# Optimization experiments

Hardware: AMD Instinct MI355X
Metric: run time of the kernel (lower is better)

## Reference

```python
"""One layer of a hybrid diffusion / flow-matching backbone over latent tokens.

The layer uses parallel head groups (Hymba-style). One combined input projection
feeds two token mixers that read the same adaLN-modulated, RMS-normalised input:
  * 2-D neighbourhood attention (NATTEN style) over the 64-wide latent grid,
    min(8, ROWS) x 16 clamped window, learned 2-D relative position bias, plus
    all context keys in the same softmax;
  * bidirectional gated linear attention (GLA, chunked), with a separate
    low-rank forget gate per direction, 2-D axial rotary on q/k, and latent scans
    that start from the final context state of the same direction.
The head-group outputs are concatenated and passed through one output
projection. This is followed by a SwiGLU channel mixer. Both sub-layers use
sandwich RMSNorm and adaLN shift/scale/gate from SiLU(c). Context tokens are an
un-noised prefix that shares all layer weights, is modulated by c_ctx, and reads
only context tokens.

Inputs:  x (BATCH, SEQ, D_MODEL), c (BATCH, D_MODEL), ctx (BATCH, CTX_LEN, D_MODEL),
         c_ctx (D_MODEL,), per-layer weights with a leading DEPTH axis.
Output:  latent stream (BATCH, SEQ, D_MODEL).
"""
import jax, jax.numpy as jnp
from jax import lax
import numpy as np

D_MODEL = 1024
BATCH = 8
SEQ = 8192
DEPTH = 1

GRID_W = 64
CTX_LEN = 256

NA_HEADS = 8
NA_HEAD_DIM = 64
NA_WIN_ROWS = 8
NA_WIN_COLS = 16
NA_WIDTH = NA_HEADS * NA_HEAD_DIM

GLA_HEADS = 4
GLA_KEY_DIM = 64
GLA_VAL_DIM = 128
GLA_QK_WIDTH = GLA_HEADS * GLA_KEY_DIM
GLA_V_WIDTH = GLA_HEADS * GLA_VAL_DIM
GLA_GATE_RANK = 16
GLA_GATE_TAU = 16.0
GLA_CHUNK = 64

MIX_WIDTH = NA_WIDTH + GLA_V_WIDTH
IN_SPLITS = (NA_WIDTH, NA_WIDTH, NA_WIDTH, GLA_QK_WIDTH, GLA_QK_WIDTH,
             GLA_V_WIDTH, GLA_V_WIDTH, GLA_GATE_RANK, GLA_GATE_RANK)
IN_WIDTH = 3 * NA_WIDTH + 2 * GLA_QK_WIDTH + 2 * GLA_V_WIDTH + 2 * GLA_GATE_RANK

FFN_HIDDEN = ((8 * D_MODEL + 3 * 256 - 1) // (3 * 256)) * 256
ROPE_BASE = 10000.0
NORM_EPS = 1e-6


def rmsnorm(x, g):
    xf = x.astype(jnp.float32)
    y = xf * lax.rsqrt(jnp.mean(xf * xf, axis=-1, keepdims=True) + NORM_EPS)
    return (y * g.astype(jnp.float32)).astype(x.dtype)


def modulate(x, shift, scale):
    return x * (1 + scale) + shift


def ada_mod(cond, w_mod, b_mod):
    return jnp.split(jax.nn.silu(cond) @ w_mod + b_mod, 6, axis=-1)


def split_proj(p):
    offs = [int(o) for o in np.cumsum(IN_SPLITS)[:-1]]
    return jnp.split(p, offs, axis=-1)


def to_heads(t, n_heads):
    b, l, _ = t.shape
    return t.reshape(b, l, n_heads, -1).transpose(0, 2, 1, 3)


def from_heads(t):
    b, h, l, d = t.shape
    return t.transpose(0, 2, 1, 3).reshape(b, l, h * d)


def rope_1d(x, pos):
    half = x.shape[-1] // 2
    inv = ROPE_BASE ** (-jnp.arange(half, dtype=jnp.float32) / half)
    ang = pos.astype(jnp.float32)[:, None] * inv[None, :]
    cos, sin = jnp.cos(ang).astype(x.dtype), jnp.sin(ang).astype(x.dtype)
    x1, x2 = x[..., :half], x[..., half:]
    return jnp.concatenate([x1 * cos - x2 * sin, x1 * sin + x2 * cos], axis=-1)


def axial_rope(x):
    l = x.shape[2]
    t = jnp.arange(l)
    half = x.shape[-1] // 2
    return jnp.concatenate([rope_1d(x[..., :half], t // GRID_W),
                            rope_1d(x[..., half:], t % GRID_W)], axis=-1)


def neighbourhood_attention(q, k, v, k_ctx, v_ctx, rpb):
    """q,k,v (B,H,L,dh) latent; k_ctx,v_ctx (B,H,CTX,dh); rpb (H, 2*NA_WIN_ROWS-1, 2*NA_WIN_COLS-1).
    Each latent query attends in one softmax to its clamped kr x NA_WIN_COLS grid
    neighbourhood (keys gathered per query grid row) plus all context keys."""
    b, h, l, dh = q.shape
    rows = l // GRID_W
    kr = min(NA_WIN_ROWS, rows)
    kw = NA_WIN_COLS
    grid = lambda t: t.reshape(b, h, rows, GRID_W, dh)
    qg, kg, vg = grid(q * dh ** -0.5), grid(k), grid(v)
    cols = np.arange(GRID_W)
    col_start = np.clip(cols - kw // 2, 0, GRID_W - kw)
    col_idx = col_start[:, None] + np.arange(kw)[None, :]
    col_off = col_idx - cols[:, None] + (kw - 1)
    rpb_cols = rpb[:, :, col_off]

    def one_row(r):
        rs = jnp.clip(r - kr // 2, 0, rows - kr)
        q_r = lax.dynamic_index_in_dim(qg, r, axis=2, keepdims=False)
        k_band = lax.dynamic_slice_in_dim(kg, rs, kr, axis=2)
        v_band = lax.dynamic_slice_in_dim(vg, rs, kr, axis=2)
        k_win = k_band[:, :, :, col_idx]
        v_win = v_band[:, :, :, col_idx]
        row_off = rs + jnp.arange(kr) - r + (NA_WIN_ROWS - 1)
        bias = jnp.take(rpb_cols, row_off, axis=1).transpose(0, 2, 1, 3)
        s_loc = (jnp.einsum('bhcd,bhrcwd->bhcrw', q_r, k_win).astype(jnp.float32)
                 + bias[None].astype(jnp.float32))
        s_ctx = jnp.einsum('bhcd,bhnd->bhcn', q_r, k_ctx).astype(jnp.float32)
        s = jnp.concatenate([s_loc.reshape(b, h, GRID_W, kr * kw), s_ctx], axis=-1)
        p = jax.nn.softmax(s, axis=-1).astype(v.dtype)
        p_loc = p[..., :kr * kw].reshape(b, h, GRID_W, kr, kw)
        p_ctx = p[..., kr * kw:]
        return (jnp.einsum('bhcrw,bhrcwd->bhcd', p_loc, v_win)
                + jnp.einsum('bhcn,bhnd->bhcd', p_ctx, v_ctx))

    out = lax.map(one_row, jnp.arange(rows))
    return out.transpose(1, 2, 0, 3, 4).reshape(b, h, l, dh)


def ctx_self_attention(q, k, v):
    s = jnp.einsum('bhqd,bhkd->bhqk', q * q.shape[-1] ** -0.5, k).astype(jnp.float32)
    return jnp.einsum('bhqk,bhkd->bhqd', jax.nn.softmax(s, axis=-1).astype(v.dtype), v)


def gla_chunked(q, k, v, logg, s0):
    """Gated linear attention scan, chunk form.
    q,k,logg (B,H,L,dk); v (B,H,L,dv); s0 (B,H,dk,dv) initial state.
    S_t = diag(alpha_t) S_{t-1} + k_t^T v_t ; o_t = q_t S_t."""
    b_, h, l, _ = q.shape
    dv = v.shape[-1]
    n = l // GLA_CHUNK
    ch = lambda t: t.astype(jnp.float32).reshape(b_, h, n, GLA_CHUNK, t.shape[-1])
    q, k, v, logg = ch(q), ch(k), ch(v), ch(logg)
    bcum = jnp.cumsum(logg, axis=3)
    b_end = bcum[:, :, :, -1:, :]
    q_dec = q * jnp.exp(bcum)
    k_inv = k * jnp.exp(-bcum)
    k_end = k * jnp.exp(b_end - bcum)
    lower = jnp.tril(jnp.ones((GLA_CHUNK, GLA_CHUNK), dtype=bool))
    attn = jnp.where(lower, jnp.einsum('bhncd,bhnsd->bhncs', q_dec, k_inv), 0.0)
    o_intra = jnp.einsum('bhncs,bhnse->bhnce', attn, v)
    kv_chunk = jnp.einsum('bhncd,bhnce->bhnde', k_end, v)
    decay = jnp.exp(b_end[:, :, :, 0, :])

    def step(s, inp):
        d, kv = inp
        return d[..., None] * s + kv, s

    _, s_prev = lax.scan(step, s0.astype(jnp.float32),
                         (jnp.moveaxis(decay, 2, 0), jnp.moveaxis(kv_chunk, 2, 0)))
    s_prev = jnp.moveaxis(s_prev, 0, 2)
    o_inter = jnp.einsum('bhncd,bhnde->bhnce', q_dec, s_prev)
    return (o_intra + o_inter).reshape(b_, h, l, dv)


def gla_final_state(k, v, logg):
    k, v, logg = k.astype(jnp.float32), v.astype(jnp.float32), logg.astype(jnp.float32)
    bcum = jnp.cumsum(logg, axis=2)
    return jnp.einsum('bhtd,bhte->bhde', k * jnp.exp(bcum[:, :, -1:] - bcum), v)


def gla_output(o, r, gain):
    o = o * lax.rsqrt(jnp.mean(o * o, axis=-1, keepdims=True) + NORM_EPS)
    y = from_heads(o) * gain.astype(jnp.float32) * jax.nn.silu(r.astype(jnp.float32))
    return y.astype(r.dtype)


def project(h, w_in, wa2_f, ba_f, wa2_b, ba_b):
    na_q, na_k, na_v, gq, gk, gv, gr, af, ab = split_proj(h @ w_in)
    logf = jax.nn.log_sigmoid((af @ wa2_f + ba_f).astype(jnp.float32)) / GLA_GATE_TAU
    logb = jax.nn.log_sigmoid((ab @ wa2_b + ba_b).astype(jnp.float32)) / GLA_GATE_TAU
    return (to_heads(na_q, NA_HEADS), to_heads(na_k, NA_HEADS), to_heads(na_v, NA_HEADS),
            to_heads(gq, GLA_HEADS), to_heads(gk, GLA_HEADS), to_heads(gv, GLA_HEADS), gr,
            to_heads(logf, GLA_HEADS), to_heads(logb, GLA_HEADS))


def mixer(h, hc, w_in, na_rpb, wa2_f, ba_f, wa2_b, ba_b, gla_norm, w_out, with_ctx_out):
    nq, nk, nv, gq, gk, gv, gr, lf, lb = project(h, w_in, wa2_f, ba_f, wa2_b, ba_b)
    cnq, cnk, cnv, cgq, cgk, cgv, cgr, clf, clb = project(hc, w_in, wa2_f, ba_f, wa2_b, ba_b)
    flip = lambda t: jnp.flip(t, axis=2)
    na_out = from_heads(neighbourhood_attention(nq, nk, nv, cnk, cnv, na_rpb))
    gq = axial_rope(gq) * GLA_KEY_DIM ** -0.5
    gk = axial_rope(gk)
    s_f = gla_final_state(cgk, cgv, clf)
    s_b = gla_final_state(flip(cgk), flip(cgv), flip(clb))
    o = (gla_chunked(gq, gk, gv, lf, s_f)
         + flip(gla_chunked(flip(gq), flip(gk), flip(gv), flip(lb), s_b)))
    gla_out = gla_output(o, gr, gla_norm)
    y = jnp.concatenate([na_out, gla_out.astype(na_out.dtype)], axis=-1) @ w_out
    if not with_ctx_out:
        return y, None
    cgq = cgq * GLA_KEY_DIM ** -0.5
    zero = jnp.zeros_like(s_f)
    co = (gla_chunked(cgq, cgk, cgv, clf, zero)
          + flip(gla_chunked(flip(cgq), flip(cgk), flip(cgv), flip(clb), zero)))
    na_c = from_heads(ctx_self_attention(cnq, cnk, cnv))
    yc = jnp.concatenate([na_c, gla_output(co, cgr, gla_norm).astype(na_c.dtype)], axis=-1) @ w_out
    return y, yc


def swiglu(h, w_gate_up, w_down):
    g, u = jnp.split(h @ w_gate_up, 2, axis=-1)
    return (jax.nn.silu(g) * u) @ w_down


def setup_inputs(seed: int = 0) -> dict:
    key = jax.random.key(seed)
    ks = jax.random.split(key, 20)
    nrm = lambda k, shape, scale: jax.random.normal(k, shape, jnp.float32) * scale
    gain = lambda k, width: 1.0 + nrm(k, (DEPTH, width), 0.05)
    return {
        "x": nrm(ks[0], (BATCH, SEQ, D_MODEL), 1.0),
        "c": nrm(ks[1], (BATCH, D_MODEL), 1.0),
        "ctx": nrm(ks[2], (BATCH, CTX_LEN, D_MODEL), 1.0),
        "c_ctx": nrm(ks[3], (D_MODEL,), 1.0),
        "w_mod": nrm(ks[4], (DEPTH, D_MODEL, 6 * D_MODEL), 0.5 * D_MODEL ** -0.5),
        "b_mod": nrm(ks[5], (DEPTH, 6 * D_MODEL), 0.02),
        "norm_pre_mix": gain(ks[6], D_MODEL),
        "norm_post_mix": gain(ks[7], D_MODEL),
        "norm_pre_ffn": gain(ks[8], D_MODEL),
        "norm_post_ffn": gain(ks[9], D_MODEL),
        "w_in": nrm(ks[10], (DEPTH, D_MODEL, IN_WIDTH), D_MODEL ** -0.5),
        "na_rpb": nrm(ks[11], (DEPTH, NA_HEADS, 2 * NA_WIN_ROWS - 1, 2 * NA_WIN_COLS - 1), 0.1),
        "gla_wa2_f": nrm(ks[12], (DEPTH, GLA_GATE_RANK, GLA_QK_WIDTH), GLA_GATE_RANK ** -0.5),
        "gla_ba_f": nrm(ks[13], (DEPTH, GLA_QK_WIDTH), 0.1),
        "gla_wa2_b": nrm(ks[14], (DEPTH, GLA_GATE_RANK, GLA_QK_WIDTH), GLA_GATE_RANK ** -0.5),
        "gla_ba_b": nrm(ks[15], (DEPTH, GLA_QK_WIDTH), 0.1),
        "gla_norm": gain(ks[16], GLA_V_WIDTH),
        "w_out": nrm(ks[17], (DEPTH, MIX_WIDTH, D_MODEL), MIX_WIDTH ** -0.5),
        "w_gate_up": nrm(ks[18], (DEPTH, D_MODEL, 2 * FFN_HIDDEN), D_MODEL ** -0.5),
        "w_down": nrm(ks[19], (DEPTH, FFN_HIDDEN, D_MODEL), FFN_HIDDEN ** -0.5),
    }


def reference(x, c, ctx, c_ctx, w_mod, b_mod, norm_pre_mix, norm_post_mix, norm_pre_ffn,
              norm_post_ffn, w_in, na_rpb, gla_wa2_f, gla_ba_f, gla_wa2_b, gla_ba_b,
              gla_norm, w_out, w_gate_up, w_down):
    for i in range(DEPTH):
        last = i == DEPTH - 1
        sh1, sc1, gt1, sh2, sc2, gt2 = [m[:, None, :] for m in ada_mod(c, w_mod[i], b_mod[i])]
        csh1, csc1, cgt1, csh2, csc2, cgt2 = ada_mod(c_ctx, w_mod[i], b_mod[i])
        h = modulate(rmsnorm(x, norm_pre_mix[i]), sh1, sc1)
        hc = modulate(rmsnorm(ctx, norm_pre_mix[i]), csh1, csc1)
        y, yc = mixer(h, hc, w_in[i], na_rpb[i], gla_wa2_f[i], gla_ba_f[i], gla_wa2_b[i],
                      gla_ba_b[i], gla_norm[i], w_out[i], not last)
        x = x + gt1 * rmsnorm(y, norm_post_mix[i])
        h = modulate(rmsnorm(x, norm_pre_ffn[i]), sh2, sc2)
        x = x + gt2 * rmsnorm(swiglu(h, w_gate_up[i], w_down[i]), norm_post_ffn[i])
        if not last:
            ctx = ctx + cgt1 * rmsnorm(yc, norm_post_mix[i])
            hc = modulate(rmsnorm(ctx, norm_pre_ffn[i]), csh2, csc2)
            ctx = ctx + cgt2 * rmsnorm(swiglu(hc, w_gate_up[i], w_down[i]), norm_post_ffn[i])
    return x
```

## Files before the change

### kernel.hip

```cpp
#include <hip/hip_runtime.h>
#include <hip/hip_cooperative_groups.h>
#include <cstdio>
#include <cstdint>
namespace cg = cooperative_groups;

#ifndef MK_PER_PHASE
#define MK_PER_PHASE 0
#endif
#ifndef MK_REP_PHASE
#define MK_REP_PHASE -1
#endif
#ifndef MK_CG_SEAMS
#define MK_CG_SEAMS 0
#endif

namespace pg8 {
#define PG8_LAS __attribute__((address_space(3)))
typedef unsigned short bf16_t;
typedef short bf16x8 __attribute__((ext_vector_type(8)));
typedef float f32x4 __attribute__((ext_vector_type(4)));
typedef unsigned u32x4 __attribute__((ext_vector_type(4)));
constexpr int BM = 256, BK = 64, HALF = 128, HTB = HALF * BK * 2, STAGE_BYTES = 8 * HTB, NXCD = 8, WGM = 8;

__host__ __device__ __forceinline__ int lds_byte(int r, int c) { const int st = (r >> 4) * 2 + (c >> 5), rr = r & 15, cc = c & 31, ob = rr * 64 + cc * 2; return st * 1024 + (ob ^ (((ob >> 9) & 1) << 5)); }
__host__ __device__ __forceinline__ void stage_rc(int b, int& R, int& C) { const int st = b / 1024, sb = b % 1024, swz = sb ^ (((sb >> 9) & 1) << 5); R = (st >> 1) * 16 + swz / 64; C = (st & 1) * 32 + (swz % 64) / 2; }
__host__ __device__ __forceinline__ int perm32(int rho) { const int n = rho >> 4, i = rho & 15; return 8 * (i >> 2) + 4 * n + (i & 3); }

struct Unit { int pm, pn, kind; const char* a; const char* b; };
struct Gemm { const bf16_t* A; const bf16_t* Bt; int M, N, K; };

struct StaticOrder {
    int nM, nN, nwg, G, c, rev; const char* A; const char* Bt; size_t tstep;
    __host__ __device__ void init(const Gemm& g, int G_, int c_, int rev_ = 0) { nM = g.M / BM; nN = g.N / BM; nwg = nM * nN; G = G_; c = c_; rev = rev_; A = (const char*)g.A; Bt = (const char*)g.Bt; tstep = (size_t)BM * g.K * 2; }
    __host__ __device__ void map(int wgid, Unit& u) const {
        { const int q = nwg / NXCD, r = nwg % NXCD, xcd = wgid % NXCD, off = wgid / NXCD; wgid = (xcd < r ? xcd * (q + 1) : r * (q + 1) + (xcd - r) * q) + off; }
        const int nig = WGM * nN, gid = wgid / nig, fm = gid * WGM, gsz = (nM - fm) < WGM ? (nM - fm) : WGM;
        u.pm = fm + ((wgid % nig) % gsz); if (rev) u.pm = nM - 1 - u.pm; u.pn = (wgid % nig) / gsz; u.kind = 0; u.a = A + (size_t)u.pm * tstep; u.b = Bt + (size_t)u.pn * tstep;
    }
    __host__ __device__ bool next(int i, Unit& u) const { const long L = (long)i * G + c; if (L >= nwg) return false; map((int)L, u); return true; }
    __device__ __forceinline__ void a_ready(const Unit&) const {}
    __device__ __forceinline__ void done(const Unit&) const {}
};
struct DualOrder {
    StaticOrder o1, o2; int G, c;
    __host__ __device__ bool next(int i, Unit& u) const { const long L = (long)i * G + c; if (L >= o1.nwg + o2.nwg) return false;
        if (L < o1.nwg) o1.map((int)L, u); else { o2.map((int)(L - o1.nwg), u); u.kind = 1; } return true; }
    __device__ __forceinline__ void a_ready(const Unit&) const {}
    __device__ __forceinline__ void done(const Unit&) const {}
};

__device__ __forceinline__ unsigned cvt_pk_bf16(float lo, float hi) { unsigned r; asm volatile("v_cvt_pk_bf16_f32 %0, %1, %2" : "=v"(r) : "v"(lo), "v"(hi)); return r; }

struct EpiStore {
    static constexpr bool PERM = true, AFTER_DRAIN = false;
    bf16_t* O; int nrows;
    __device__ __forceinline__ void operator()(const f32x4 (&acc)[2][2][4][2], const Unit& u, int wr, int wc, int fr, int fq) const {
        const int row0 = u.pm * BM + wr * 64 + fr, col0 = wc * 32 + 8 * fq; bf16_t* blk = O + (size_t)u.pn * nrows * 256;
#pragma unroll
        for (int ai = 0; ai < 2; ++ai)
#pragma unroll
            for (int m = 0; m < 4; ++m) { bf16_t* rowp = blk + (size_t)(row0 + ai * HALF + m * 16) * 256 + col0;
#pragma unroll
                for (int bj = 0; bj < 2; ++bj) { const f32x4 v0 = acc[ai][bj][m][0], v1 = acc[ai][bj][m][1];
                    u32x4 w; w.x = cvt_pk_bf16(v0[0], v0[1]); w.y = cvt_pk_bf16(v0[2], v0[3]); w.z = cvt_pk_bf16(v1[0], v1[1]); w.w = cvt_pk_bf16(v1[2], v1[3]);
                    *(u32x4*)(rowp + bj * HALF) = w; } }
    }
};
struct EpiStoreBlk {
    static constexpr bool PERM = true, AFTER_DRAIN = false;
    bf16_t* O; int nrows;
    __device__ __forceinline__ void operator()(const f32x4 (&acc)[2][2][4][2], const Unit& u, int wr, int wc, int fr, int fq) const {
        const int row0 = u.pm * BM + wr * 64 + fr;
#pragma unroll
        for (int ai = 0; ai < 2; ++ai)
#pragma unroll
            for (int m = 0; m < 4; ++m) { const int r = row0 + ai * HALF + m * 16;
#pragma unroll
                for (int bj = 0; bj < 2; ++bj) { const f32x4 v0 = acc[ai][bj][m][0], v1 = acc[ai][bj][m][1];
                    u32x4 w; w.x = cvt_pk_bf16(v0[0], v0[1]); w.y = cvt_pk_bf16(v0[2], v0[3]); w.z = cvt_pk_bf16(v1[0], v1[1]); w.w = cvt_pk_bf16(v1[2], v1[3]);
                    const int g32 = u.pn * 8 + bj * 4 + wc;
                    *(u32x4*)(O + ((size_t)g32 * (nrows >> 4) + (r >> 4)) * 512 + fq * 128 + (r & 15) * 8) = w; } }
    }
};
struct EpiDual {
    static constexpr bool PERM = true, AFTER_DRAIN = false;
    EpiStore e0; EpiStoreBlk e1;
    __device__ __forceinline__ void operator()(const f32x4 (&acc)[2][2][4][2], const Unit& u, int wr, int wc, int fr, int fq) const { if (u.kind == 0) e0(acc, u, wr, wc, fr, fq); else e1(acc, u, wr, wc, fr, fq); }
};
struct EpiStoreSsq {
    static constexpr bool PERM = true, AFTER_DRAIN = false;
    bf16_t* O; int ldc; float* ssq;
    __device__ __forceinline__ void operator()(const f32x4 (&acc)[2][2][4][2], const Unit& u, int wr, int wc, int fr, int fq) const {
        const int row0 = u.pm * BM + wr * 64 + fr, col0 = u.pn * BM + wc * 32 + 8 * fq;
#pragma unroll
        for (int ai = 0; ai < 2; ++ai)
#pragma unroll
            for (int m = 0; m < 4; ++m) { const int row = row0 + ai * HALF + m * 16; bf16_t* rowp = O + (size_t)row * ldc + col0; float s = 0.f;
#pragma unroll
                for (int bj = 0; bj < 2; ++bj) { const f32x4 v0 = acc[ai][bj][m][0], v1 = acc[ai][bj][m][1];
                    s += (v0[0] * v0[0] + v0[1] * v0[1]) + (v0[2] * v0[2] + v0[3] * v0[3]) + (v1[0] * v1[0] + v1[1] * v1[1]) + (v1[2] * v1[2] + v1[3] * v1[3]);
                    u32x4 w; w.x = cvt_pk_bf16(v0[0], v0[1]); w.y = cvt_pk_bf16(v0[2], v0[3]); w.z = cvt_pk_bf16(v1[0], v1[1]); w.w = cvt_pk_bf16(v1[2], v1[3]);
                    *(u32x4*)(rowp + bj * HALF) = w; }
                s += __shfl_xor(s, 16); s += __shfl_xor(s, 32);
                if (fq == 0) ssq[(size_t)row * 16 + u.pn * 4 + wc] = s; }
    }
};
struct EpiSwiglu {
    static constexpr bool PERM = true, AFTER_DRAIN = false;
    bf16_t* O; int ldc;
    __device__ __forceinline__ void operator()(const f32x4 (&acc)[2][2][4][2], const Unit& u, int wr, int wc, int fr, int fq) const {
        const int row0 = u.pm * BM + wr * 64 + fr, col0 = u.pn * HALF + wc * 32 + 8 * fq;
#pragma unroll
        for (int ai = 0; ai < 2; ++ai)
#pragma unroll
            for (int m = 0; m < 4; ++m) { bf16_t* rowp = O + (size_t)(row0 + ai * HALF + m * 16) * ldc + col0; float a[8];
#pragma unroll
                for (int n = 0; n < 2; ++n)
#pragma unroll
                    for (int i = 0; i < 4; ++i) { const float g = acc[ai][0][m][n][i], uu = acc[ai][1][m][n][i]; a[n * 4 + i] = g * __builtin_amdgcn_rcpf(1.0f + __expf(-g)) * uu; }
                u32x4 w; w.x = cvt_pk_bf16(a[0], a[1]); w.y = cvt_pk_bf16(a[2], a[3]); w.z = cvt_pk_bf16(a[4], a[5]); w.w = cvt_pk_bf16(a[6], a[7]);
                *(u32x4*)rowp = w; }
    }
};

template <class Epi, class Sched, bool ALIGN_EPI = false, bool SP2 = false>
__device__ __forceinline__ void gemm_phase(PG8_LAS unsigned char* lds, const Gemm g, const Sched& S, const Epi& E) {
    const int tid = threadIdx.x, wid = __builtin_amdgcn_readfirstlane(tid >> 6), lane = tid & 63, wr = wid >> 2, wc = wid & 3, fr = lane & 15, fq = lane >> 4;
    const int K = g.K, nt = K / BK;
    unsigned voffA[2], voffB[2];
#pragma unroll
    for (int i = 0; i < 2; ++i) { int R, C; stage_rc(tid * 16 + i * 8192, R, C); const int Rb = Epi::PERM ? ((R & ~31) + perm32(R & 31)) : R;
        voffA[i] = (unsigned)(R * K + C) * 2u; voffB[i] = (unsigned)(Rb * K + C) * 2u; }
    const size_t kstep = (size_t)(BK * 2);
    const size_t hstep = (size_t)HALF * K * 2;
    const unsigned ldsw = (unsigned)wid * 1024u;
    const int aoff = lds_byte(wr * 64 + fr, fq * 8), boff = lds_byte(wc * 32 + fr, fq * 8);
#define PG8_SA(b, h) (((b) * 2 + (h)) * HTB)
#define PG8_SB(b, h) ((4 + (b) * 2 + (h)) * HTB)
#define PG8_STAGE(bufoff, gbase, voff) do { _Pragma("unroll") for (int _i = 0; _i < 2; ++_i) \
        __builtin_amdgcn_global_load_lds((const unsigned*)((const char*)(gbase) + (voff)[_i]), (PG8_LAS unsigned*)(lds + (bufoff) + ldsw + _i * 8192), 16, 0, 0); } while (0)
#define PG8_LDA(dst, b, h) do { _Pragma("unroll") for (int m = 0; m < 4; ++m) _Pragma("unroll") for (int k = 0; k < 2; ++k) dst[m][k] = *(const PG8_LAS bf16x8*)(lds + PG8_SA(b, h) + aoff + m * 2048 + k * 1024); } while (0)
#define PG8_LDB(dst, b, h) do { _Pragma("unroll") for (int n = 0; n < 2; ++n) _Pragma("unroll") for (int k = 0; k < 2; ++k) dst[n][k] = *(const PG8_LAS bf16x8*)(lds + PG8_SB(b, h) + boff + n * 2048 + k * 1024); } while (0)
#define PG8_MMA(ai, bj, At, Bt) do { __builtin_amdgcn_s_setprio(1); _Pragma("unroll") for (int m = 0; m < 4; ++m) _Pragma("unroll") for (int n = 0; n < 2; ++n) _Pragma("unroll") for (int k = 0; k < 2; ++k) \
        acc[ai][bj][m][n] = __builtin_amdgcn_mfma_f32_16x16x32_bf16(Bt[n][k], At[m][k], acc[ai][bj][m][n], 0, 0, 0); __builtin_amdgcn_s_setprio(0); } while (0)
#define PG8_WAIT_V(n) asm volatile("s_waitcnt vmcnt(" #n ")" ::: "memory")
#define PG8_WAIT_L(n) asm volatile("s_waitcnt lgkmcnt(" #n ")" ::: "memory")
#define PG8_BAR __builtin_amdgcn_s_barrier()
#define PG8_SCHED __builtin_amdgcn_sched_barrier(0)
    Unit cur, nxt; int ui = 0;
    if (!S.next(0, cur)) return;
    f32x4 acc[2][2][4][2];
#pragma unroll
    for (int a = 0; a < 2; ++a)
#pragma unroll
        for (int b = 0; b < 2; ++b)
#pragma unroll
            for (int m = 0; m < 4; ++m)
#pragma unroll
                for (int n = 0; n < 2; ++n) acc[a][b][m][n] = (f32x4){0.f, 0.f, 0.f, 0.f};
    bf16x8 At[4][2], B0[2][2], B1[2][2];
    const char* cA = cur.a; const char* cB = cur.b;
    S.a_ready(cur);
    if constexpr (SP2) {
        PG8_STAGE(PG8_SB(0, 0), cB, voffB); PG8_STAGE(PG8_SB(0, 1), cB + hstep, voffB); PG8_STAGE(PG8_SA(0, 0), cA, voffA); PG8_STAGE(PG8_SA(0, 1), cA + hstep, voffA);
        if (wr == 1) PG8_BAR;
        PG8_WAIT_V(2); PG8_BAR;
        PG8_STAGE(PG8_SB(1, 0), cB + kstep, voffB); PG8_STAGE(PG8_SA(1, 0), cA + kstep, voffA); PG8_STAGE(PG8_SB(1, 1), cB + hstep + kstep, voffB);
        PG8_WAIT_V(6); PG8_BAR;
    } else {
        PG8_STAGE(PG8_SB(0, 0), cB, voffB); PG8_STAGE(PG8_SA(0, 0), cA, voffA); PG8_STAGE(PG8_SB(0, 1), cB + hstep, voffB); PG8_STAGE(PG8_SA(0, 1), cA + hstep, voffA);
        if (wr == 1) PG8_BAR;
        PG8_WAIT_V(4); PG8_BAR;
        PG8_STAGE(PG8_SB(1, 0), cB + kstep, voffB); PG8_STAGE(PG8_SA(1, 0), cA + kstep, voffA); PG8_STAGE(PG8_SB(1, 1), cB + hstep + kstep, voffB);
        PG8_WAIT_V(6); PG8_BAR;
    }
    for (;;) {
        const bool has_next = S.next(ui + 1, nxt);
        const char* nA = has_next ? nxt.a : cA; const char* nB = has_next ? nxt.b : cB;
        for (int t = 0; t < nt; t += 2) {
            const bool last = (t == nt - 2);
            const char* a1 = cA + (size_t)(t + 1) * kstep;
            const char* a2 = last ? nA : cA + (size_t)(t + 2) * kstep; const char* b2 = last ? nB : cB + (size_t)(t + 2) * kstep;
            const char* a3 = a2 + kstep; const char* b3 = b2 + kstep;
            if (last && has_next) S.a_ready(nxt);
            if constexpr (SP2) {
            PG8_LDB(B0, 0, 0); PG8_LDB(B1, 0, 1); PG8_SCHED; PG8_LDA(At, 0, 0); PG8_STAGE(PG8_SA(1, 1), a1 + hstep, voffA);
            PG8_WAIT_V(8); PG8_WAIT_L(0); PG8_BAR; PG8_MMA(0, 0, At, B0); PG8_MMA(0, 1, At, B1); PG8_BAR; PG8_SCHED;
            PG8_LDA(At, 0, 1); PG8_STAGE(PG8_SB(0, 0), b2, voffB); PG8_STAGE(PG8_SB(0, 1), b2 + hstep, voffB); PG8_STAGE(PG8_SA(0, 0), a2, voffA);
            PG8_WAIT_V(8); PG8_WAIT_L(0); PG8_BAR; PG8_MMA(1, 0, At, B0); PG8_MMA(1, 1, At, B1); PG8_BAR; PG8_SCHED;
            PG8_LDB(B0, 1, 0); PG8_LDB(B1, 1, 1); PG8_SCHED; PG8_LDA(At, 1, 0); PG8_STAGE(PG8_SA(0, 1), a2 + hstep, voffA);
            PG8_WAIT_V(8); PG8_WAIT_L(0); PG8_BAR; PG8_MMA(0, 0, At, B0); PG8_MMA(0, 1, At, B1); PG8_BAR; PG8_SCHED;
            PG8_LDA(At, 1, 1); PG8_STAGE(PG8_SB(1, 0), b3, voffB); PG8_STAGE(PG8_SB(1, 1), b3 + hstep, voffB); PG8_STAGE(PG8_SA(1, 0), a3, voffA);
            PG8_WAIT_V(8); PG8_WAIT_L(0); PG8_BAR; PG8_MMA(1, 0, At, B0); PG8_MMA(1, 1, At, B1); PG8_BAR; PG8_SCHED;
            } else {
            PG8_LDB(B0, 0, 0); PG8_SCHED; PG8_LDA(At, 0, 0); PG8_STAGE(PG8_SA(1, 1), a1 + hstep, voffA);
            PG8_WAIT_L(8); PG8_BAR; PG8_WAIT_L(0); PG8_MMA(0, 0, At, B0); PG8_BAR; PG8_SCHED;
            PG8_LDB(B1, 0, 1); PG8_STAGE(PG8_SB(0, 0), b2, voffB);
            PG8_BAR; PG8_WAIT_L(0); PG8_MMA(0, 1, At, B1); PG8_BAR;
            PG8_LDA(At, 0, 1); PG8_STAGE(PG8_SA(0, 0), a2, voffA);
            PG8_BAR; PG8_WAIT_L(0); PG8_MMA(1, 0, At, B0); PG8_BAR; PG8_SCHED;
            PG8_STAGE(PG8_SB(0, 1), b2 + hstep, voffB);
            PG8_WAIT_V(6); PG8_BAR; PG8_MMA(1, 1, At, B1); PG8_BAR;
            PG8_LDB(B0, 1, 0); PG8_SCHED; PG8_LDA(At, 1, 0); PG8_STAGE(PG8_SA(0, 1), a2 + hstep, voffA);
            PG8_WAIT_L(8); PG8_BAR; PG8_WAIT_L(0); PG8_MMA(0, 0, At, B0); PG8_BAR; PG8_SCHED;
            PG8_LDB(B1, 1, 1); PG8_STAGE(PG8_SB(1, 0), b3, voffB);
            PG8_BAR; PG8_WAIT_L(0); PG8_MMA(0, 1, At, B1); PG8_BAR;
            PG8_LDA(At, 1, 1); PG8_STAGE(PG8_SA(1, 0), a3, voffA);
            PG8_BAR; PG8_WAIT_L(0); PG8_MMA(1, 0, At, B0); PG8_BAR; PG8_SCHED;
            PG8_STAGE(PG8_SB(1, 1), b3 + hstep, voffB);
            PG8_WAIT_V(6); PG8_BAR; PG8_MMA(1, 1, At, B1); PG8_BAR;
            }
        }
        if constexpr (ALIGN_EPI) { if (wr == 0) PG8_BAR; }
        if constexpr (!Epi::AFTER_DRAIN) { E(acc, cur, wr, wc, fr, fq); S.done(cur); }
        if (!has_next) break;
#pragma unroll
        for (int a = 0; a < 2; ++a)
#pragma unroll
            for (int b = 0; b < 2; ++b)
#pragma unroll
                for (int m = 0; m < 4; ++m)
#pragma unroll
                    for (int n = 0; n < 2; ++n) acc[a][b][m][n] = (f32x4){0.f, 0.f, 0.f, 0.f};
        cur = nxt; cA = nA; cB = nB; ++ui;
        if constexpr (ALIGN_EPI) { if (wr == 1) PG8_BAR; }
    }
    PG8_WAIT_V(0);
    if constexpr (!ALIGN_EPI) { if (wr == 0) PG8_BAR; }
    PG8_BAR;
#undef PG8_SA
#undef PG8_SB
#undef PG8_STAGE
#undef PG8_LDA
#undef PG8_LDB
#undef PG8_MMA
#undef PG8_WAIT_V
#undef PG8_WAIT_L
#undef PG8_BAR
#undef PG8_SCHED
}
}

typedef unsigned short bf16;
typedef short bf16x8 __attribute__((ext_vector_type(8)));
typedef float f32x4 __attribute__((ext_vector_type(4)));
typedef unsigned u32x4 __attribute__((ext_vector_type(4)));
typedef unsigned u32x2 __attribute__((ext_vector_type(2)));
#define LAS __attribute__((address_space(3)))

constexpr int NB = 8, SEQ = 8192, DM = 1024, CTXL = 256;
constexpr int MLAT = NB * SEQ, MCTX = NB * CTXL, MTOT = MLAT + MCTX;
constexpr int LDP = 2304;
constexpr int CQ = 0, CK = 512, CGQ = 1024, CGK = 1280, CGR = 1536, CAF = 2048, CAB = 2064;
__device__ __forceinline__ size_t vt_off(int row, int tok) { return ((size_t)(tok >> 5) * 64 + (row >> 4)) * 512 + ((tok >> 3) & 3) * 128 + (row & 15) * 8; }
__device__ __forceinline__ size_t p1_off(int row, int col) { return ((size_t)(col >> 8) * MTOT + row) * 256 + (col & 255); }
constexpr int FFN = 2816, NMOD = 6 * DM;
constexpr int NCH = 132;
constexpr float EPS = 1e-6f;

constexpr size_t MiB = 1u << 20;
constexpr size_t WS_CTL = 0, CTL_ZERO_BYTES = 1 * MiB;
constexpr size_t WS_MOD = 1 * MiB;
constexpr size_t WS_ROPE = 1 * MiB + 512 * 1024;
constexpr size_t WS_WMAIN = 2 * MiB;
constexpr size_t WS_WV = 7 * MiB;
constexpr size_t WS_WOUT = 9 * MiB;
constexpr size_t WS_WGU = 11 * MiB;
constexpr size_t WS_WDOWN = 22 * MiB;
constexpr size_t WS_H = 32 * MiB;
constexpr size_t WS_P1 = 164 * MiB;
constexpr size_t WS_VT = 461 * MiB;
constexpr size_t WS_KV = 593 * MiB;
constexpr size_t WS_DEC = 725 * MiB;
constexpr size_t WS_SSQ1 = 728 * MiB;
constexpr size_t WS_SSQ2 = 732 * MiB;
constexpr size_t WS_MIX = 736 * MiB;
constexpr size_t WS_Y = WS_KV;
constexpr size_t WS_ACT = WS_P1;
constexpr size_t WS_DOWN = WS_MIX;
constexpr size_t WS_X1B = 864 * MiB;
constexpr size_t WS_END = 992 * MiB;
static_assert(WS_P1 + (size_t)MTOT * LDP * 2 <= WS_VT && WS_VT + (size_t)1024 * MTOT * 2 <= WS_KV && WS_KV + (size_t)64 * NCH * 128 * 64 * 2 <= WS_DEC, "ws map");
static_assert(WS_ACT + (size_t)MLAT * FFN * 2 <= WS_KV && WS_H + (size_t)MTOT * DM * 2 <= WS_P1 && WS_MIX + (size_t)MLAT * DM * 2 <= WS_END, "ws map 2");

constexpr int LDS_BYTES = 147456;
constexpr int NTHREADS = 512;

__device__ __forceinline__ unsigned f2bf(float f) { unsigned u = __builtin_bit_cast(unsigned, f); return (u + 0x7fffu + ((u >> 16) & 1u)) >> 16; }
typedef float f32x2_t __attribute__((ext_vector_type(2)));
typedef __bf16 bf16x2_t __attribute__((ext_vector_type(2)));
__device__ __forceinline__ unsigned pk2(float lo, float hi) { const f32x2_t v = {lo, hi}; return __builtin_bit_cast(unsigned, __builtin_convertvector(v, bf16x2_t)); }
__device__ __forceinline__ float bflo(unsigned w) { return __builtin_bit_cast(float, w << 16); }
__device__ __forceinline__ float bfhi(unsigned w) { return __builtin_bit_cast(float, w & 0xffff0000u); }
__device__ __forceinline__ float wave_sum(float v) {
#pragma unroll
    for (int o = 1; o < 64; o <<= 1) v += __shfl_xor(v, o);
    return v;
}
__device__ __forceinline__ void unpack8(const u32x4 w, float (&o)[8]) { o[0] = bflo(w.x); o[1] = bfhi(w.x); o[2] = bflo(w.y); o[3] = bfhi(w.y); o[4] = bflo(w.z); o[5] = bfhi(w.z); o[6] = bflo(w.w); o[7] = bfhi(w.w); }
__device__ __forceinline__ float logsig16(float z) { return (fminf(z, 0.f) - __logf(1.0f + __expf(-fabsf(z)))) * (1.0f / 16.0f); }

#define XB_TMO      128
#define XB_XCNT(j)  (256  + 64 * (j))
#define XB_XSUB(j)  (1280 + 64 * (j))
#define XB_XGEN(j)  (2304 + 64 * (j))
#define XB_TOP      3328
#define XB_TOPGEN   3392
#define XCD_BAR_WORDS 3456
#define XB_SPIN_CAP (1u << 18)
__device__ __forceinline__ unsigned xb_ld(unsigned* p)              { return __hip_atomic_load(p, __ATOMIC_RELAXED, __HIP_MEMORY_SCOPE_AGENT); }
__device__ __forceinline__ unsigned xb_add(unsigned* p, unsigned v) { return __hip_atomic_fetch_add(p, v, __ATOMIC_RELAXED, __HIP_MEMORY_SCOPE_AGENT); }
__device__ __forceinline__ unsigned xb_xcc_id() { return (unsigned)__builtin_amdgcn_s_getreg((3 << 11) | 20) & 0xFu; }
#define XB_SPIN(cond, bar) do { unsigned _sp = 0; while (cond) { __builtin_amdgcn_s_sleep(1); \
    if ((++_sp & 255u) == 0u) { if (xb_ld(&(bar)[XB_TMO])) break; if (_sp > XB_SPIN_CAP) { atomicAdd(&(bar)[XB_TMO], 1u); break; } } } } while (0)
struct XcdBarrier { unsigned* bar; unsigned x; volatile unsigned* st; };
__device__ __forceinline__ XcdBarrier xcd_barrier_post(unsigned* bar, volatile unsigned* st) {
    XcdBarrier b; b.bar = bar; b.x = xb_xcc_id(); b.st = st;
    if (threadIdx.x == 0) (void)xb_add(&bar[XB_XCNT(b.x)], 1u);
    return b;
}
__device__ __forceinline__ void xcd_barrier_complete(unsigned* bar, unsigned x, unsigned& nloc, unsigned& nx) {
    const unsigned G = gridDim.x * gridDim.y * gridDim.z;
    unsigned sum, cnt, mine, sp = 0u;
    for (;;) {
        sum = 0u; cnt = 0u; mine = 0u;
#pragma unroll
        for (unsigned j = 0; j < 16; ++j) { const unsigned c = xb_ld(&bar[XB_XCNT(j)]); sum += c; cnt += (c > 0u) ? 1u : 0u; mine = (j == x) ? c : mine; }
        if (sum == G) break;
        __builtin_amdgcn_s_sleep(1);
        if ((++sp & 255u) == 0u) { if (xb_ld(&bar[XB_TMO])) break; if (sp > XB_SPIN_CAP) { atomicAdd(&bar[XB_TMO], 1u); break; } }
    }
    nloc = mine > 0u ? mine : 1u; nx = cnt > 0u ? cnt : 1u;
}
__device__ __forceinline__ void xcd_barrier(const XcdBarrier& b) {
    asm volatile("s_waitcnt vmcnt(0)" ::: "memory");
    __syncthreads();
    if (threadIdx.x == 0) {
        unsigned* bar = b.bar;
        __builtin_amdgcn_s_waitcnt(0);
        unsigned nloc = b.st[0], nx = b.st[1];
        if (nloc == 0u) { xcd_barrier_complete(bar, b.x, nloc, nx); b.st[0] = nloc; b.st[1] = nx; }
        const unsigned old = xb_add(&bar[XB_XSUB(b.x)], 1u);
        const unsigned gen = old / nloc;
        if (old + 1u == (gen + 1u) * nloc) {
            __builtin_amdgcn_fence(__ATOMIC_RELEASE, "agent");
            asm volatile("s_waitcnt vmcnt(0)" ::: "memory");
            const unsigned og = xb_add(&bar[XB_TOP], 1u);
            const unsigned tg = og / nx;
            if (og + 1u == (tg + 1u) * nx) xb_add(&bar[XB_TOPGEN], 1u);
            else XB_SPIN(xb_ld(&bar[XB_TOPGEN]) == tg, bar);
            __builtin_amdgcn_fence(__ATOMIC_ACQUIRE, "agent");
            xb_add(&bar[XB_XGEN(b.x)], 1u);
            asm volatile("s_waitcnt vmcnt(0)" ::: "memory");
        } else {
            XB_SPIN(xb_ld(&bar[XB_XGEN(b.x)]) == gen, bar);
            __builtin_amdgcn_fence(__ATOMIC_ACQUIRE, "agent");
            asm volatile("s_waitcnt vmcnt(0)" ::: "memory");
        }
    }
    __syncthreads();
}

struct Frame {
    unsigned char* lds;
    int tid, lane, wave, G;
    const float *x, *c, *ctx, *c_ctx, *w_mod, *b_mod, *g_pre_mix, *g_post_mix, *g_pre_ffn, *g_post_ffn, *w_in, *rpb, *wa2_f, *ba_f, *wa2_b, *ba_b, *gla_norm, *w_out, *w_gu, *w_down;
    float* out;
    float *MOD, *ROPE, *DEC, *SSQ1, *SSQ2;
    bf16 *WMAIN, *WV, *WOUT, *WGU, *WDOWN, *H, *P1, *VT, *KV, *MIX, *Y, *ACT, *DOWN, *X1B;
};

__device__ __forceinline__ void ph0_mod(const Frame& F) {
    float* S = (float*)F.lds;
    float* PART = S + 9 * 1024;
    for (int i = F.tid; i < 9 * 1024; i += NTHREADS) { const int r = i >> 10, k = i & 1023; const float v = r < 8 ? F.c[r * 1024 + k] : F.c_ctx[k]; S[i] = v / (1.0f + expf(-v)); }
    __syncthreads();
    for (int cgp = blockIdx.x; cgp < 256; cgp += F.G) {
        const int n0 = cgp * 24, cgi = F.tid % 6, ks = F.tid / 6;
        float acc[9][4];
#pragma unroll
        for (int r = 0; r < 9; ++r)
#pragma unroll
            for (int j = 0; j < 4; ++j) acc[r][j] = 0.f;
        if (ks < 85) {
            for (int k = ks; k < 1024; k += 85) { const f32x4 w = *(const f32x4*)(F.w_mod + (size_t)k * NMOD + n0 + 4 * cgi);
#pragma unroll
                for (int r = 0; r < 9; ++r) { const float s = S[r * 1024 + k]; acc[r][0] += s * w[0]; acc[r][1] += s * w[1]; acc[r][2] += s * w[2]; acc[r][3] += s * w[3]; } }
#pragma unroll
            for (int r = 0; r < 9; ++r)
#pragma unroll
                for (int j = 0; j < 4; ++j) PART[(ks * 9 + r) * 24 + cgi * 4 + j] = acc[r][j];
        }
        __syncthreads();
        if (F.tid < 216) { const int r = F.tid / 24, col = F.tid % 24; float s = 0.f; for (int k2 = 0; k2 < 85; ++k2) s += PART[(k2 * 9 + r) * 24 + col]; F.MOD[r * NMOD + n0 + col] = s + F.b_mod[n0 + col]; }
        __syncthreads();
    }
    for (int i = blockIdx.x * NTHREADS + F.tid; i < 128 * 16; i += F.G * NTHREADS) {
        const int pos = i >> 4, ii = i & 15; const float inv = (float)pow(10000.0, -(double)ii / 16.0); const float ang = (float)pos * inv;
        F.ROPE[i] = (float)cos((double)ang); F.ROPE[2048 + i] = (float)sin((double)ang);
    }
}

__device__ __forceinline__ void transpose_item(const float* W, int ldn, int k0, int nsrc0, bf16* WT, int ldk, int drow0, float* scr, int lane) {
#pragma unroll 8
    for (int i = 0; i < 32; ++i) { const int kk = 2 * i + (lane >> 5); scr[kk * 33 + (lane & 31)] = W[(size_t)(k0 + kk) * ldn + nsrc0 + (lane & 31)]; }
    __builtin_amdgcn_wave_barrier();
    const int c = lane & 7;
#pragma unroll
    for (int j = 0; j < 4; ++j) { const int n = (lane >> 3) + 8 * j; const float* s = scr + (8 * c) * 33 + n;
        u32x4 o; o.x = pk2(s[0 * 33], s[1 * 33]); o.y = pk2(s[2 * 33], s[3 * 33]); o.z = pk2(s[4 * 33], s[5 * 33]); o.w = pk2(s[6 * 33], s[7 * 33]);
        *(u32x4*)(WT + (size_t)(drow0 + n) * ldk + k0 + 8 * c) = o; }
    __builtin_amdgcn_wave_barrier();
}
constexpr int TI_MAIN = 16 * 65, TI_V = 16 * 32, TI_OUT = 16 * 32, TI_GU = 16 * 176, TI_DOWN = 44 * 32, TI_ALL = TI_MAIN + TI_V + TI_OUT + TI_GU + TI_DOWN;
__device__ __forceinline__ void transpose_dispatch(const Frame& F, int it, float* scr) {
    int r = it;
    if (r < TI_MAIN) { const int kb = r / 65, nb = r % 65, dr = nb * 32; const int sc = dr < 1024 ? dr : (dr < 1536 ? dr + 512 : dr + 1024); transpose_item(F.w_in, 3104, kb * 64, sc, F.WMAIN, DM, dr, scr, F.lane); return; } r -= TI_MAIN;
    if (r < TI_V) { const int kb = r / 32, nb = r % 32, dr = nb * 32; const int sc = dr < 512 ? dr + 1024 : dr + 1536; transpose_item(F.w_in, 3104, kb * 64, sc, F.WV, DM, dr, scr, F.lane); return; } r -= TI_V;
    if (r < TI_OUT) { const int kb = r / 32, nb = r % 32; transpose_item(F.w_out, DM, kb * 64, nb * 32, F.WOUT, DM, nb * 32, scr, F.lane); return; } r -= TI_OUT;
    if (r < TI_GU) { const int kb = r / 176, nb = r % 176, dr = nb * 32, pn = dr >> 8, jj = dr & 255; const int sc = jj < 128 ? 128 * pn + jj : FFN + 128 * pn + (jj - 128); transpose_item(F.w_gu, 2 * FFN, kb * 64, sc, F.WGU, DM, dr, scr, F.lane); return; } r -= TI_GU;
    { const int kb = r / 32, nb = r % 32; transpose_item(F.w_down, DM, kb * 64, nb * 32, F.WDOWN, FFN, nb * 32, scr, F.lane); }
}
__device__ __forceinline__ void ph2_tail_weights(const Frame& F, int nunits) {
    const int nfull = nunits % F.G, c = (int)blockIdx.x;
    const int rank = (c >= nfull) ? c - nfull : -1, nidle = F.G - nfull;
    __syncthreads();
    if (rank < 0) return;
    float* scr = (float*)(F.lds + F.wave * 16384);
    for (int it = TI_MAIN + TI_V + rank * 8 + F.wave; it < TI_ALL; it += nidle * 8) transpose_dispatch(F, it, scr);
}
__device__ __forceinline__ void ph1_rows(const Frame& F) {
    const int gw = blockIdx.x * 8 + F.wave, NGW = F.G * 8;
    int curb = -1; f32x4 cA[4], cB[4];
#pragma unroll
    for (int j = 0; j < 4; ++j) { cA[j] = (f32x4){0.f, 0.f, 0.f, 0.f}; cB[j] = cA[j]; }
    for (int row0 = gw; row0 < MTOT; row0 += 2 * NGW) {
        const int nr = (row0 + NGW < MTOT) ? 2 : 1;
        f32x4 v[2][4];
#pragma unroll
        for (int q = 0; q < 2; ++q) { const int row = (q < nr) ? row0 + q * NGW : row0; const float* src = row < MLAT ? F.x + (size_t)row * DM : F.ctx + (size_t)(row - MLAT) * DM;
#pragma unroll
            for (int j = 0; j < 4; ++j) v[q][j] = __builtin_nontemporal_load((const f32x4*)src + F.lane + 64 * j); }
#pragma unroll
        for (int q = 0; q < 2; ++q) { if (q < nr) { const int row = row0 + q * NGW; const int b = row < MLAT ? (row >> 13) : 8; float ss = 0.f;
#pragma unroll
            for (int j = 0; j < 4; ++j) ss += (v[q][j][0] * v[q][j][0] + v[q][j][1] * v[q][j][1]) + (v[q][j][2] * v[q][j][2] + v[q][j][3] * v[q][j][3]);
            if (b != curb) { curb = b;
#pragma unroll
                for (int j = 0; j < 4; ++j) { const int col = 4 * (F.lane + 64 * j); const f32x4 g = *(const f32x4*)(F.g_pre_mix + col), sh = *(const f32x4*)(F.MOD + b * NMOD + col), sc = *(const f32x4*)(F.MOD + b * NMOD + DM + col);
                    cA[j] = g * (sc + 1.0f); cB[j] = sh; } }
            const float rstd = 1.0f / sqrtf(wave_sum(ss) * (1.0f / DM) + EPS);
#pragma unroll
            for (int j = 0; j < 4; ++j) { const f32x4 o = v[q][j] * rstd * cA[j] + cB[j]; u32x2 w; w.x = pk2(o[0], o[1]); w.y = pk2(o[2], o[3]); *(u32x2*)(F.H + (size_t)row * DM + 4 * (F.lane + 64 * j)) = w; } } }
    }
    float* scr = (float*)(F.lds + F.wave * 16384);
    for (int it = gw; it < TI_MAIN + TI_V; it += NGW) transpose_dispatch(F, it, scr);
    for (int i = blockIdx.x * NTHREADS + F.tid; i < 224 * 1024 / 8; i += F.G * NTHREADS) *((u32x4*)(F.WMAIN + (size_t)2080 * DM) + i) = (u32x4){0u, 0u, 0u, 0u};
}

struct RopeCS { f32x4 c0, c1, s0, s1; };
__device__ __forceinline__ void rope_cs_issue(const float* rope, int dc, int posr, int posc, RopeCS& R) {
    const int pos = (dc >> 2) ? posc : posr, i0 = 8 * (dc & 1);
    R.c0 = *(const f32x4*)(rope + pos * 16 + i0); R.c1 = *(const f32x4*)(rope + pos * 16 + i0 + 4); R.s0 = *(const f32x4*)(rope + 2048 + pos * 16 + i0); R.s1 = *(const f32x4*)(rope + 2048 + pos * 16 + i0 + 4);
}
__device__ __forceinline__ int rope_partner(int dc) { return ((dc & 3) < 2) ? dc + 2 : dc - 2; }
__device__ __forceinline__ void rope_apply(const u32x4 mine, const u32x4 part, const RopeCS& R, int dc, bool do_rope, float (&o)[8]) {
    float a[8]; unpack8(mine, a);
    if (!do_rope) {
#pragma unroll
        for (int j = 0; j < 8; ++j) o[j] = a[j];
        return; }
    float p[8]; unpack8(part, p);
    const bool first = (dc & 3) < 2;
    const float cs[8] = {R.c0[0], R.c0[1], R.c0[2], R.c0[3], R.c1[0], R.c1[1], R.c1[2], R.c1[3]}, sn[8] = {R.s0[0], R.s0[1], R.s0[2], R.s0[3], R.s1[0], R.s1[1], R.s1[2], R.s1[3]};
#pragma unroll
    for (int j = 0; j < 8; ++j) o[j] = first ? (a[j] * cs[j] - p[j] * sn[j]) : (p[j] * sn[j] + a[j] * cs[j]);
}
__device__ __forceinline__ void stage_gate_weights(const Frame& F, u32x4* WB, float* BAS) {
    for (int e = F.tid; e < 2048; e += NTHREADS) { const int ln = e & 63, dt = (e >> 6) & 3, dirh = e >> 8, fq = ln >> 4, dd = ln & 15; const float* wa = (dirh >> 2) ? F.wa2_b : F.wa2_f; const int hh = dirh & 3;
        u32x4 v = (u32x4){0u, 0u, 0u, 0u};
        if (fq < 2) { float t[8];
#pragma unroll
            for (int jj = 0; jj < 8; ++jj) t[jj] = wa[(8 * fq + jj) * 256 + hh * 64 + 16 * dt + dd];
            v.x = pk2(t[0], t[1]); v.y = pk2(t[2], t[3]); v.z = pk2(t[4], t[5]); v.w = pk2(t[6], t[7]); }
        WB[e] = v; }
    { const int dh = F.tid >> 6, dd = F.tid & 63; BAS[F.tid] = ((dh >> 2) ? F.ba_b : F.ba_f)[(dh & 3) * 64 + dd]; }
}

__device__ __forceinline__ void gate_cum16(const bf16x8 (&a)[2][2], const bf16x8 wb, float ba, int dir, int lane, float (&r)[2][8], float& bend) {
    const int fq = lane >> 4, dl = lane & 15;
#pragma unroll
    for (int h2 = 0; h2 < 2; ++h2)
#pragma unroll
        for (int t = 0; t < 2; ++t) { const f32x4 z = __builtin_amdgcn_mfma_f32_16x16x32_bf16(a[h2][t], wb, (f32x4){0.f, 0.f, 0.f, 0.f}, 0, 0, 0);
#pragma unroll
            for (int q = 0; q < 4; ++q) r[h2][4 * t + q] = logsig16(z[q] + ba); }
    if (dir == 0) {
#pragma unroll
        for (int h2 = 0; h2 < 2; ++h2)
#pragma unroll
            for (int i = 1; i < 8; ++i) r[h2][i] += r[h2][i - 1];
    } else {
#pragma unroll
        for (int h2 = 0; h2 < 2; ++h2)
#pragma unroll
            for (int i = 6; i >= 0; --i) r[h2][i] += r[h2][i + 1];
    }
    const float T0 = dir ? r[0][0] : r[0][7], T1 = dir ? r[1][0] : r[1][7];
    float t0[4], t1[4];
#pragma unroll
    for (int k = 0; k < 4; ++k) { t0[k] = __shfl(T0, dl + 16 * k); t1[k] = __shfl(T1, dl + 16 * k); }
    const float s0 = (t0[0] + t0[1]) + (t0[2] + t0[3]), s1 = (t1[0] + t1[1]) + (t1[2] + t1[3]);
    float o0 = 0.f, o1 = 0.f;
#pragma unroll
    for (int k = 0; k < 4; ++k) { const bool in = dir ? (k > fq) : (k < fq); o0 += in ? t0[k] : 0.f; o1 += in ? t1[k] : 0.f; }
    if (dir == 0) o1 += s0; else o0 += s1;
    bend = s0 + s1;
#pragma unroll
    for (int i = 0; i < 8; ++i) { r[0][i] += o0; r[1][i] += o1; }
}

__device__ __forceinline__ void ph3_gla_kv(const Frame& F) {
    float* KF = (float*)F.lds;
    bf16* KETF = (bf16*)(KF + 64 * 68);
    bf16* KETB = KETF + 64 * 72;
    u32x4* WB = (u32x4*)(KETB + 64 * 72);
    float* BAS = (float*)(WB + 2048);
    const int tid = F.tid, lane = F.lane, w = F.wave;
    stage_gate_weights(F, WB, BAS);
    __syncthreads();
    const int c = tid >> 3, dc = tid & 7, pdc = rope_partner(dc), fr = lane & 15, fq = lane >> 4;
    auto geom = [&](int it, int& h, int& ch, int& tok0, bool& isctx, size_t& itf, size_t& itb) {
        const int n = it % NCH, bh = it / NCH; h = bh & 3; const int b = bh >> 2;
        isctx = n < 4; ch = isctx ? n : n - 4;
        tok0 = isctx ? MLAT + b * CTXL + 64 * ch : b * SEQ + 64 * ch;
        const int nb = isctx ? 3 - n : 4 + (127 - ch);
        itf = (size_t)(bh * 2) * NCH + n; itb = (size_t)(bh * 2 + 1) * NCH + nb;
    };
    const int gdir = w >> 2, gdt = w & 3, gd = 16 * gdt + fr, gkap = 8 * (fr >> 2) + (fr & 3);
    u32x4 pkm, pkp; RopeCS pcs; bf16x8 pbv[2], pga[2][2];
    auto issue_a = [&](int it) { int h, ch, tok0; bool isctx; size_t itf, itb; geom(it, h, ch, tok0, isctx, itf, itb);
        pkm = *(const u32x4*)(F.P1 + p1_off(tok0 + c, CGK + h * 64 + 8 * dc)); pkp = *(const u32x4*)(F.P1 + p1_off(tok0 + c, CGK + h * 64 + 8 * pdc));
#pragma unroll
        for (int h2 = 0; h2 < 2; ++h2)
#pragma unroll
            for (int t = 0; t < 2; ++t) pga[h2][t] = *(const bf16x8*)(F.P1 + p1_off(tok0 + 32 * h2 + gkap + 4 * t, CAF + 16 * gdir + 8 * (fq & 1)));
        rope_cs_issue(F.ROPE, dc, ch, c, pcs); };
    auto issue_c = [&](int it) { int h, ch, tok0; bool isctx; size_t itf, itb; geom(it, h, ch, tok0, isctx, itf, itb);
        pbv[0] = *(const bf16x8*)(F.VT + vt_off(512 + h * 128 + 16 * w + fr, tok0 + 8 * fq)); pbv[1] = *(const bf16x8*)(F.VT + vt_off(512 + h * 128 + 16 * w + fr, tok0 + 32 + 8 * fq)); };
    const int NIT = 32 * NCH;
    if ((int)blockIdx.x < NIT) { issue_a(blockIdx.x); issue_c(blockIdx.x); }
    for (int it = blockIdx.x; it < NIT; it += F.G) {
        int h, ch, tok0; bool isctx; size_t itf, itb; geom(it, h, ch, tok0, isctx, itf, itb);
        const int itn = (it + F.G < NIT) ? it + F.G : it;
        float gr_[2][8], bend;
        {
            float k8[8];
            rope_apply(pkm, pkp, pcs, dc, !isctx, k8);
            *(f32x4*)(KF + c * 68 + 8 * dc) = (f32x4){k8[0], k8[1], k8[2], k8[3]}; *(f32x4*)(KF + c * 68 + 8 * dc + 4) = (f32x4){k8[4], k8[5], k8[6], k8[7]};
            const bf16x8 zero = (bf16x8){0, 0, 0, 0, 0, 0, 0, 0};
            bf16x8 ga[2][2];
#pragma unroll
            for (int h2 = 0; h2 < 2; ++h2)
#pragma unroll
                for (int t = 0; t < 2; ++t) ga[h2][t] = (fq < 2) ? pga[h2][t] : zero;
            issue_a(itn);
            const bf16x8 wb = __builtin_bit_cast(bf16x8, WB[((gdir * 4 + h) * 4 + gdt) * 64 + lane]); const float ba = BAS[(gdir * 4 + h) * 64 + gd];
            gate_cum16(ga, wb, ba, gdir, lane, gr_, bend);
        }
        __syncthreads();
        {
            bf16* KET = gdir ? KETB : KETF;
#pragma unroll
            for (int h2 = 0; h2 < 2; ++h2) { float ke[8];
#pragma unroll
                for (int i = 0; i < 8; ++i) ke[i] = KF[(32 * h2 + 8 * fq + i) * 68 + gd] * __expf(bend - gr_[h2][i]);
                u32x4 o; o.x = pk2(ke[0], ke[1]); o.y = pk2(ke[2], ke[3]); o.z = pk2(ke[4], ke[5]); o.w = pk2(ke[6], ke[7]);
                *(u32x4*)(KET + gd * 72 + 32 * h2 + 8 * fq) = o; }
            if (fq == 0) F.DEC[(gdir ? itb : itf) * 64 + gd] = __expf(bend);
        }
        __syncthreads();
        {
            const bf16x8 bv0 = pbv[0], bv1 = pbv[1];
            bf16* dstf = F.KV + (itf * 128 + 16 * w + fr) * 64 + 8 * fq; bf16* dstb = F.KV + (itb * 128 + 16 * w + fr) * 64 + 8 * fq;
            const int kapr = 8 * (fr >> 2) + (fr & 3);
#pragma unroll
            for (int p = 0; p < 2; ++p) { f32x4 af_[2], ab_[2];
#pragma unroll
                for (int t = 0; t < 2; ++t) { const int row = 32 * p + kapr + 4 * t; f32x4 accf = (f32x4){0.f, 0.f, 0.f, 0.f}, accb = accf;
                    const bf16x8 af0 = *(const bf16x8*)(KETF + row * 72 + 8 * fq), af1 = *(const bf16x8*)(KETF + row * 72 + 32 + 8 * fq);
                    const bf16x8 ab0 = *(const bf16x8*)(KETB + row * 72 + 8 * fq), ab1 = *(const bf16x8*)(KETB + row * 72 + 32 + 8 * fq);
                    accf = __builtin_amdgcn_mfma_f32_16x16x32_bf16(af0, bv0, accf, 0, 0, 0); accb = __builtin_amdgcn_mfma_f32_16x16x32_bf16(ab0, bv0, accb, 0, 0, 0);
                    accf = __builtin_amdgcn_mfma_f32_16x16x32_bf16(af1, bv1, accf, 0, 0, 0); accb = __builtin_amdgcn_mfma_f32_16x16x32_bf16(ab1, bv1, accb, 0, 0, 0);
                    af_[t] = accf; ab_[t] = accb; }
                u32x4 o; o.x = pk2(af_[0][0], af_[0][1]); o.y = pk2(af_[0][2], af_[0][3]); o.z = pk2(af_[1][0], af_[1][1]); o.w = pk2(af_[1][2], af_[1][3]); *(u32x4*)(dstf + 32 * p) = o;
                o.x = pk2(ab_[0][0], ab_[0][1]); o.y = pk2(ab_[0][2], ab_[0][3]); o.z = pk2(ab_[1][0], ab_[1][1]); o.w = pk2(ab_[1][2], ab_[1][3]); *(u32x4*)(dstb + 32 * p) = o; }
            issue_c(itn);
        }
    }
    __syncthreads();
}

__device__ __forceinline__ void ph4_gla_scan(const Frame& F) {
    constexpr int UB = 12;
    for (int idx = blockIdx.x * NTHREADS + F.tid; idx < 64 * 2048; idx += F.G * NTHREADS) {
        const int seq = idx >> 11, within = idx & 2047, e = within >> 4, d = 4 * (within & 15);
        bf16* p = F.KV + ((size_t)seq * NCH * 128 + e) * 64 + d; const float* dp = F.DEC + (size_t)seq * NCH * 64 + d;
        float s0 = 0.f, s1 = 0.f, s2 = 0.f, s3 = 0.f;
        for (int n0 = 0; n0 < NCH; n0 += UB) {
            u32x2 kv[UB]; f32x4 dc[UB];
#pragma unroll
            for (int u = 0; u < UB; ++u) { kv[u] = *(const u32x2*)(p + (size_t)(n0 + u) * 128 * 64); dc[u] = *(const f32x4*)(dp + (n0 + u) * 64); }
#pragma unroll
            for (int u = 0; u < UB; ++u) {
                u32x2 o; o.x = pk2(s0, s1); o.y = pk2(s2, s3); *(u32x2*)(p + (size_t)(n0 + u) * 128 * 64) = o;
                s0 = dc[u][0] * s0 + bflo(kv[u].x); s1 = dc[u][1] * s1 + bfhi(kv[u].x); s2 = dc[u][2] * s2 + bflo(kv[u].y); s3 = dc[u][3] * s3 + bfhi(kv[u].y); }
        }
    }
}

__device__ __forceinline__ void ph5_gla_out(const Frame& F) {
    float* BCF = (float*)F.lds;
    float* BCB = BCF + 64 * 68;
    float* SS = BCB + 64 * 68;
    bf16* QDF = (bf16*)(SS + 512);
    bf16* KIF = QDF + 64 * 72;
    bf16* QDB = KIF + 64 * 72;
    bf16* KIB = QDB + 64 * 72;
    bf16* AT = KIB + 64 * 72;
    u32x4* WB = (u32x4*)(AT + 64 * 72);
    float* BAS = (float*)(WB + 2048);
    float* GN = BAS + 512;
    const int tid = F.tid, lane = F.lane, w = F.wave, fr = lane & 15, fq = lane >> 4;
    stage_gate_weights(F, WB, BAS);
    GN[tid] = F.gla_norm[tid];
    __syncthreads();
    const int c = tid >> 3, dc = tid & 7, pdc = rope_partner(dc);
    const int gdir = w >> 2, gdt = w & 3, gd = 16 * gdt + fr, gkap = 8 * (fr >> 2) + (fr & 3);
    u32x4 pqm, pqp, pkm, pkp; RopeCS pcs; u32x2 pgr[4]; bf16x8 pav[2], pasf[2], pasb[2], pga[2][2];
    auto issue_a = [&](int it) { const int j = it & 127, h = (it >> 7) & 3, b = it >> 9; const int tok0 = b * SEQ + 64 * j;
        pqm = *(const u32x4*)(F.P1 + p1_off(tok0 + c, CGQ + h * 64 + 8 * dc)); pqp = *(const u32x4*)(F.P1 + p1_off(tok0 + c, CGQ + h * 64 + 8 * pdc));
        pkm = *(const u32x4*)(F.P1 + p1_off(tok0 + c, CGK + h * 64 + 8 * dc)); pkp = *(const u32x4*)(F.P1 + p1_off(tok0 + c, CGK + h * 64 + 8 * pdc));
#pragma unroll
        for (int h2 = 0; h2 < 2; ++h2)
#pragma unroll
            for (int t = 0; t < 2; ++t) pga[h2][t] = *(const bf16x8*)(F.P1 + p1_off(tok0 + 32 * h2 + gkap + 4 * t, CAF + 16 * gdir + 8 * (fq & 1)));
        rope_cs_issue(F.ROPE, dc, j, c, pcs);
#pragma unroll
        for (int ct = 0; ct < 4; ++ct) pgr[ct] = *(const u32x2*)(F.P1 + p1_off(tok0 + 16 * ct + fr, CGR + h * 128 + 16 * w + 4 * fq)); };
    auto issue_e = [&](int it) { const int j = it & 127, h = (it >> 7) & 3, b = it >> 9; const int tok0 = b * SEQ + 64 * j;
        const int seqf = (b * 4 + h) * 2, seqb = seqf + 1;
        const bf16* vrow = F.VT + vt_off(512 + h * 128 + 16 * w + fr, tok0 + 8 * fq); const bf16* vrow1 = F.VT + vt_off(512 + h * 128 + 16 * w + fr, tok0 + 32 + 8 * fq);
        const bf16* sfp = F.KV + (((size_t)seqf * NCH + 4 + j) * 128 + 16 * w + fr) * 64 + 8 * fq;
        const bf16* sbp = F.KV + (((size_t)seqb * NCH + 4 + (127 - j)) * 128 + 16 * w + fr) * 64 + 8 * fq;
        pav[0] = *(const bf16x8*)vrow; pav[1] = *(const bf16x8*)vrow1; pasf[0] = *(const bf16x8*)sfp; pasf[1] = *(const bf16x8*)(sfp + 32); pasb[0] = *(const bf16x8*)sbp; pasb[1] = *(const bf16x8*)(sbp + 32); };
    const int NIT = NB * 4 * 128;
    if ((int)blockIdx.x < NIT) { issue_a(blockIdx.x); issue_e(blockIdx.x); }
    for (int it = blockIdx.x; it < NIT; it += F.G) {
        const int j = it & 127, h = (it >> 7) & 3, b = it >> 9;
        const int tok0 = b * SEQ + 64 * j;
        const int itn = (it + F.G < NIT) ? it + F.G : it;
        float q8[8], k8[8]; u32x2 gr[4];
        {
            rope_apply(pqm, pqp, pcs, dc, true, q8);
            rope_apply(pkm, pkp, pcs, dc, true, k8);
#pragma unroll
            for (int ct = 0; ct < 4; ++ct) gr[ct] = pgr[ct];
            const bf16x8 zero = (bf16x8){0, 0, 0, 0, 0, 0, 0, 0};
            bf16x8 ga[2][2];
#pragma unroll
            for (int h2 = 0; h2 < 2; ++h2)
#pragma unroll
                for (int t = 0; t < 2; ++t) ga[h2][t] = (fq < 2) ? pga[h2][t] : zero;
            issue_a(itn);
            const bf16x8 wb = __builtin_bit_cast(bf16x8, WB[((gdir * 4 + h) * 4 + gdt) * 64 + lane]); const float ba = BAS[(gdir * 4 + h) * 64 + gd];
            float r[2][8], bend; gate_cum16(ga, wb, ba, gdir, lane, r, bend);
            float* BC = gdir ? BCB : BCF;
#pragma unroll
            for (int h2 = 0; h2 < 2; ++h2)
#pragma unroll
                for (int i = 0; i < 8; ++i) BC[(32 * h2 + 8 * fq + i) * 68 + gd] = r[h2][i];
        }
        __syncthreads();
        {
            const f32x4 f0 = *(const f32x4*)(BCF + c * 68 + 8 * dc), f1 = *(const f32x4*)(BCF + c * 68 + 8 * dc + 4), b0 = *(const f32x4*)(BCB + c * 68 + 8 * dc), b1 = *(const f32x4*)(BCB + c * 68 + 8 * dc + 4);
            const float bf[8] = {f0[0], f0[1], f0[2], f0[3], f1[0], f1[1], f1[2], f1[3]}, bb[8] = {b0[0], b0[1], b0[2], b0[3], b1[0], b1[1], b1[2], b1[3]};
            float qf[8], kf[8], qb[8], kb[8];
#pragma unroll
            for (int i = 0; i < 8; ++i) { qf[i] = q8[i] * __expf(bf[i]) * 0.125f; kf[i] = k8[i] * __expf(-bf[i]); qb[i] = q8[i] * __expf(bb[i]) * 0.125f; kb[i] = k8[i] * __expf(-bb[i]); }
            u32x4 o;
            o.x = pk2(qf[0], qf[1]); o.y = pk2(qf[2], qf[3]); o.z = pk2(qf[4], qf[5]); o.w = pk2(qf[6], qf[7]); *(u32x4*)(QDF + c * 72 + 8 * dc) = o;
            o.x = pk2(kf[0], kf[1]); o.y = pk2(kf[2], kf[3]); o.z = pk2(kf[4], kf[5]); o.w = pk2(kf[6], kf[7]); *(u32x4*)(KIF + c * 72 + 8 * dc) = o;
            o.x = pk2(qb[0], qb[1]); o.y = pk2(qb[2], qb[3]); o.z = pk2(qb[4], qb[5]); o.w = pk2(qb[6], qb[7]); *(u32x4*)(QDB + c * 72 + 8 * dc) = o;
            o.x = pk2(kb[0], kb[1]); o.y = pk2(kb[2], kb[3]); o.z = pk2(kb[4], kb[5]); o.w = pk2(kb[6], kb[7]); *(u32x4*)(KIB + c * 72 + 8 * dc) = o;
        }
        __syncthreads();
        {
            const int ct = w & 3, sp = w >> 2;
            const bf16x8 bqf0 = *(const bf16x8*)(QDF + (16 * ct + fr) * 72 + 8 * fq), bqf1 = *(const bf16x8*)(QDF + (16 * ct + fr) * 72 + 32 + 8 * fq);
            const bf16x8 bqb0 = *(const bf16x8*)(QDB + (16 * ct + fr) * 72 + 8 * fq), bqb1 = *(const bf16x8*)(QDB + (16 * ct + fr) * 72 + 32 + 8 * fq);
#pragma unroll
            for (int t = 0; t < 2; ++t) { const int st = 2 * sp + t;
                f32x4 af = (f32x4){0.f, 0.f, 0.f, 0.f}, ab = af;
                af = __builtin_amdgcn_mfma_f32_16x16x32_bf16(*(const bf16x8*)(KIF + (16 * st + fr) * 72 + 8 * fq), bqf0, af, 0, 0, 0);
                af = __builtin_amdgcn_mfma_f32_16x16x32_bf16(*(const bf16x8*)(KIF + (16 * st + fr) * 72 + 32 + 8 * fq), bqf1, af, 0, 0, 0);
                ab = __builtin_amdgcn_mfma_f32_16x16x32_bf16(*(const bf16x8*)(KIB + (16 * st + fr) * 72 + 8 * fq), bqb0, ab, 0, 0, 0);
                ab = __builtin_amdgcn_mfma_f32_16x16x32_bf16(*(const bf16x8*)(KIB + (16 * st + fr) * 72 + 32 + 8 * fq), bqb1, ab, 0, 0, 0);
                const int cc = 16 * ct + fr, s0 = 16 * st + 4 * fq; float tt[4];
#pragma unroll
                for (int r = 0; r < 4; ++r) { const int s = s0 + r; tt[r] = (s <= cc ? af[r] : 0.f) + (s >= cc ? ab[r] : 0.f); }
                u32x2 o; o.x = pk2(tt[0], tt[1]); o.y = pk2(tt[2], tt[3]); *(u32x2*)(AT + cc * 72 + s0) = o; }
        }
        __syncthreads();
        f32x4 o4[4];
        {
#pragma unroll
            for (int ct = 0; ct < 4; ++ct) { f32x4 acc = (f32x4){0.f, 0.f, 0.f, 0.f};
#pragma unroll
                for (int ks = 0; ks < 2; ++ks) {
                    acc = __builtin_amdgcn_mfma_f32_16x16x32_bf16(pav[ks], *(const bf16x8*)(AT + (16 * ct + fr) * 72 + 32 * ks + 8 * fq), acc, 0, 0, 0);
                    acc = __builtin_amdgcn_mfma_f32_16x16x32_bf16(pasf[ks], *(const bf16x8*)(QDF + (16 * ct + fr) * 72 + 32 * ks + 8 * fq), acc, 0, 0, 0);
                    acc = __builtin_amdgcn_mfma_f32_16x16x32_bf16(pasb[ks], *(const bf16x8*)(QDB + (16 * ct + fr) * 72 + 32 * ks + 8 * fq), acc, 0, 0, 0); }
                o4[ct] = acc;
                float p = (acc[0] * acc[0] + acc[1] * acc[1]) + (acc[2] * acc[2] + acc[3] * acc[3]); p += __shfl_xor(p, 16); p += __shfl_xor(p, 32);
                if (fq == 0) SS[w * 64 + 16 * ct + fr] = p; }
            issue_e(itn);
        }
        __syncthreads();
        {
            const f32x4 gn = *(const f32x4*)(GN + h * 128 + 16 * w + 4 * fq);
#pragma unroll
            for (int ct = 0; ct < 4; ++ct) { const int cc = 16 * ct + fr; float tot = 0.f;
#pragma unroll
                for (int w2 = 0; w2 < 8; ++w2) tot += SS[w2 * 64 + cc];
                const float rs = 1.0f / sqrtf(tot * (1.0f / 128.0f) + EPS);
                const float g[4] = {bflo(gr[ct].x), bfhi(gr[ct].x), bflo(gr[ct].y), bfhi(gr[ct].y)}; float y[4];
#pragma unroll
                for (int r = 0; r < 4; ++r) y[r] = o4[ct][r] * rs * gn[r] * (g[r] * __builtin_amdgcn_rcpf(1.0f + __expf(-g[r])));
                u32x2 o; o.x = pk2(y[0], y[1]); o.y = pk2(y[2], y[3]); *(u32x2*)(F.MIX + (size_t)(tok0 + cc) * DM + 512 + h * 128 + 16 * w + 4 * fq) = o; }
        }
        __syncthreads();
    }
}

__device__ __forceinline__ void ph5_na(const Frame& F) {
    constexpr int NT = 4;
    constexpr float LOG2E = 1.4426950408889634f, QS = 0.125f * LOG2E;
    bf16* CKs = (bf16*)F.lds;
    bf16* CVs = CKs + 256 * 72;
    float* RPB = (float*)(CVs + 64 * 264);
    bf16* QSw = (bf16*)(RPB + 468) + F.wave * (4 * 16 * 64);
    const int tid = F.tid, lane = F.lane, w = F.wave, qi = lane & 15, fq = lane >> 4;
    const int j = w & 3, sub = w >> 2;
    const int c = 16 * j + qi;
    const int kc0 = (j == 0) ? 0 : (j == 1) ? 8 : (j == 2) ? 24 : 32;
    const int cs = (c - 8 < 0) ? 0 : (c - 8 > 48 ? 48 : c - 8);
    const int kap = 8 * (qi >> 2) + (qi & 3);
    unsigned cmask = 0;
#pragma unroll
    for (int e = 0; e < 8; ++e) { const int kc = kc0 + 8 * fq + e; if (kc >= cs && kc < cs + 16) cmask |= 1u << e; }
    const int dc0 = kc0 + 8 * fq - c + 15;
    int dcc[8];
#pragma unroll
    for (int e = 0; e < 8; ++e) { const int t = dc0 + e; dcc[e] = t < 0 ? 0 : (t > 30 ? 30 : t); }
    const float NEG_INF = -__builtin_inff();
    const int ipw = (1024 + F.G - 1) / F.G;
    int cur_bh = -1;
    for (int it = blockIdx.x * ipw; it < (blockIdx.x + 1) * ipw && it < 1024; ++it) {
        const int rg = it & 15, bh = it >> 4, head = bh & 7, b = bh >> 3;
        if (bh != cur_bh) {
            cur_bh = bh;
            __syncthreads();
            { const int row = tid >> 1, hf = tid & 1; const bf16* src = F.P1 + p1_off(MLAT + b * CTXL + row, CK + head * 64 + 32 * hf);
              u32x4 v0 = *(const u32x4*)src, v1 = *(const u32x4*)(src + 8), v2 = *(const u32x4*)(src + 16), v3 = *(const u32x4*)(src + 24);
              bf16* dst = CKs + row * 72 + 32 * hf; *(u32x4*)dst = v0; *(u32x4*)(dst + 8) = v1; *(u32x4*)(dst + 16) = v2; *(u32x4*)(dst + 24) = v3; }
            { const int row = tid >> 3, sg = tid & 7; const int t0 = MLAT + b * CTXL + 32 * sg;
              u32x4 v0 = *(const u32x4*)(F.VT + vt_off(head * 64 + row, t0)), v1 = *(const u32x4*)(F.VT + vt_off(head * 64 + row, t0 + 8)), v2 = *(const u32x4*)(F.VT + vt_off(head * 64 + row, t0 + 16)), v3 = *(const u32x4*)(F.VT + vt_off(head * 64 + row, t0 + 24));
              bf16* dst = CVs + row * 264 + 32 * sg; *(u32x4*)dst = v0; *(u32x4*)(dst + 8) = v1; *(u32x4*)(dst + 16) = v2; *(u32x4*)(dst + 24) = v3; }
            if (tid < 465) RPB[tid] = F.rpb[head * 465 + tid] * LOG2E;
            __syncthreads();
        }
        const int rA = 8 * rg + 4 * sub;
        {
            bf16x8 qt[NT][2];
#pragma unroll
            for (int nt = 0; nt < NT; ++nt) { const bf16* qp = F.P1 + p1_off(b * SEQ + (rA + nt) * 64 + c, CQ + head * 64 + 8 * fq); qt[nt][0] = *(const bf16x8*)qp; qt[nt][1] = *(const bf16x8*)(qp + 32); }
#pragma unroll
            for (int nt = 0; nt < NT; ++nt)
#pragma unroll
                for (int ks = 0; ks < 2; ++ks) *(bf16x8*)(QSw + (nt * 16 + qi) * 64 + 8 * ((4 * ks + fq) ^ (qi & 7))) = qt[nt][ks];
        }
        float m[NT], l[NT]; f32x4 O[4][NT];
#pragma unroll
        for (int nt = 0; nt < NT; ++nt) { m[nt] = NEG_INF; l[nt] = 0.f;
#pragma unroll
            for (int dt = 0; dt < 4; ++dt) O[dt][nt] = (f32x4){0.f, 0.f, 0.f, 0.f}; }
        auto na_tile = [&](int nt, bool local, int kr, const bf16x8 (&kf)[2][2], const bf16x8 (&vf)[4]) {
            const int r = rA + nt;
            const bf16x8 q0 = *(const bf16x8*)(QSw + (nt * 16 + qi) * 64 + 8 * (fq ^ (qi & 7))), q1 = *(const bf16x8*)(QSw + (nt * 16 + qi) * 64 + 8 * ((4 + fq) ^ (qi & 7)));
            f32x4 s0 = (f32x4){0.f, 0.f, 0.f, 0.f}, s1 = s0;
            s0 = __builtin_amdgcn_mfma_f32_16x16x32_bf16(kf[0][0], q0, s0, 0, 0, 0); s0 = __builtin_amdgcn_mfma_f32_16x16x32_bf16(kf[0][1], q1, s0, 0, 0, 0);
            s1 = __builtin_amdgcn_mfma_f32_16x16x32_bf16(kf[1][0], q0, s1, 0, 0, 0); s1 = __builtin_amdgcn_mfma_f32_16x16x32_bf16(kf[1][1], q1, s1, 0, 0, 0);
            float sc[8];
            if (local) { const float* rp = RPB + (kr - r + 7) * 31; float bias[8];
#pragma unroll
                for (int e = 0; e < 8; ++e) bias[e] = rp[dcc[e]];
#pragma unroll
                for (int e = 0; e < 8; ++e) { const float a = (e < 4) ? s0[e & 3] : s1[e & 3]; sc[e] = ((cmask >> e) & 1u) ? a * QS + bias[e] : NEG_INF; }
            } else {
#pragma unroll
                for (int e = 0; e < 8; ++e) { const float a = (e < 4) ? s0[e & 3] : s1[e & 3]; sc[e] = a * QS; }
            }
            const float lmax = fmaxf(fmaxf(fmaxf(sc[0], sc[1]), fmaxf(sc[2], sc[3])), fmaxf(fmaxf(sc[4], sc[5]), fmaxf(sc[6], sc[7])));
            if (!__all(lmax <= m[nt] + 11.0f)) {
                float mx = fmaxf(lmax, __shfl_xor(lmax, 16)); mx = fmaxf(mx, __shfl_xor(mx, 32));
                const float mn = fmaxf(m[nt], mx), alpha = __builtin_amdgcn_exp2f(m[nt] - mn); m[nt] = mn; l[nt] *= alpha;
#pragma unroll
                for (int dt = 0; dt < 4; ++dt) O[dt][nt] = O[dt][nt] * alpha; }
            const float mn = m[nt];
            float p[8], ps = 0.f;
#pragma unroll
            for (int e = 0; e < 8; ++e) { p[e] = __builtin_amdgcn_exp2f(sc[e] - mn); ps += p[e]; }
            l[nt] += ps;
            u32x4 pw; pw.x = pk2(p[0], p[1]); pw.y = pk2(p[2], p[3]); pw.z = pk2(p[4], p[5]); pw.w = pk2(p[6], p[7]);
            const bf16x8 pf = __builtin_bit_cast(bf16x8, pw);
#pragma unroll
            for (int dt = 0; dt < 4; ++dt) O[dt][nt] = __builtin_amdgcn_mfma_f32_16x16x32_bf16(vf[dt], pf, O[dt][nt], 0, 0, 0);
            __builtin_amdgcn_sched_barrier(0);
        };
#pragma unroll 1
        for (int s = 0; s < 8; ++s) {
            bf16x8 kf[2][2], vf[4];
#pragma unroll
            for (int t = 0; t < 2; ++t) { const bf16* kp = CKs + (32 * s + kap + 4 * t) * 72 + 8 * fq; kf[t][0] = *(const bf16x8*)kp; kf[t][1] = *(const bf16x8*)(kp + 32); }
#pragma unroll
            for (int dt = 0; dt < 4; ++dt) vf[dt] = *(const bf16x8*)(CVs + (dt * 16 + qi) * 264 + 32 * s + 8 * fq);
#pragma unroll
            for (int nt = 0; nt < NT; ++nt) na_tile(nt, false, 0, kf, vf);
        }
        const int rsA = (rA - 4 < 0) ? 0 : (rA - 4 > 120 ? 120 : rA - 4);
        const int rlast = rA + NT - 1; const int rsB = (rlast - 4 < 0) ? 0 : (rlast - 4 > 120 ? 120 : rlast - 4);
        const int nloc = rsB + 8 - rsA, slast = nloc - 1;
        auto na_loadk = [&](int s, bf16x8 (&kf)[2][2]) {
            const int base_tok = b * SEQ + (rsA + s) * 64 + kc0;
#pragma unroll
            for (int t = 0; t < 2; ++t) { const bf16* kp = F.P1 + p1_off(base_tok + kap + 4 * t, CK + head * 64 + 8 * fq); kf[t][0] = *(const bf16x8*)kp; kf[t][1] = *(const bf16x8*)(kp + 32); }
        };
        auto na_step = [&](int s, const bf16x8 (&kf)[2][2]) {
            const int kr = rsA + s; const int base_tok = b * SEQ + kr * 64 + kc0;
            bf16x8 vf[4];
#pragma unroll
            for (int dt = 0; dt < 4; ++dt) vf[dt] = *(const bf16x8*)(F.VT + vt_off(head * 64 + dt * 16 + qi, base_tok + 8 * fq));
#pragma unroll
            for (int nt = 0; nt < NT; ++nt) {
                const int r = rA + nt; const int rs = (r - 4 < 0) ? 0 : (r - 4 > 120 ? 120 : r - 4);
                if (kr < rs || kr >= rs + 8) continue;
                na_tile(nt, true, kr, kf, vf);
            }
        };
        bf16x8 kfA[2][2], kfB[2][2];
        na_loadk(0, kfA);
        for (int s = 0; s < slast; s += 2) {
            na_loadk(s + 1, kfB);
            na_step(s, kfA);
            na_loadk((s + 2 < slast) ? s + 2 : slast, kfA);
            na_step(s + 1, kfB);
        }
        if (nloc & 1) na_step(slast, kfA);
#pragma unroll
        for (int nt = 0; nt < NT; ++nt) { float lt = l[nt]; lt += __shfl_xor(lt, 16); lt += __shfl_xor(lt, 32); const float inv = 1.0f / lt;
            bf16* op = F.MIX + (size_t)(b * SEQ + (rA + nt) * 64 + c) * DM + head * 64 + 4 * fq;
#pragma unroll
            for (int dt = 0; dt < 4; ++dt) { const f32x4 o = O[dt][nt] * inv; u32x2 ow; ow.x = pk2(o[0], o[1]); ow.y = pk2(o[2], o[3]); *(u32x2*)(op + 16 * dt) = ow; } }
    }
    __syncthreads();
}

__device__ __forceinline__ void ph7_mid(const Frame& F) {
    const int gw = blockIdx.x * 8 + F.wave, NGW = F.G * 8;
    int curb = -1; f32x4 c1[4], cA[4], cB[4];
#pragma unroll
    for (int j = 0; j < 4; ++j) { c1[j] = (f32x4){0.f, 0.f, 0.f, 0.f}; cA[j] = c1[j]; cB[j] = c1[j]; }
    for (int row0 = gw; row0 < MLAT; row0 += 2 * NGW) {
        const int nr = (row0 + NGW < MLAT) ? 2 : 1;
        f32x4 v[2][4]; u32x2 yw[2][4]; float sqp[2];
#pragma unroll
        for (int q = 0; q < 2; ++q) { const int row = (q < nr) ? row0 + q * NGW : row0;
#pragma unroll
            for (int j = 0; j < 4; ++j) { v[q][j] = __builtin_nontemporal_load((const f32x4*)(F.x + (size_t)row * DM) + F.lane + 64 * j); yw[q][j] = *((const u32x2*)(F.Y + (size_t)row * DM) + F.lane + 64 * j); }
            sqp[q] = F.lane < 16 ? F.SSQ1[(size_t)row * 16 + F.lane] : 0.f; }
#pragma unroll
        for (int q = 0; q < 2; ++q) { if (q < nr) { const int row = row0 + q * NGW; const int b = row >> 13;
            const float sq1 = wave_sum(sqp[q]);
            if (b != curb) { curb = b;
#pragma unroll
                for (int j = 0; j < 4; ++j) { const int col = 4 * (F.lane + 64 * j); const float* mb = F.MOD + b * NMOD;
                    c1[j] = *(const f32x4*)(mb + 2 * DM + col) * *(const f32x4*)(F.g_post_mix + col);
                    cA[j] = *(const f32x4*)(F.g_pre_ffn + col) * (*(const f32x4*)(mb + 4 * DM + col) + 1.0f); cB[j] = *(const f32x4*)(mb + 3 * DM + col); } }
            const float rstd1 = 1.0f / sqrtf(sq1 * (1.0f / DM) + EPS);
            float ss = 0.f;
#pragma unroll
            for (int j = 0; j < 4; ++j) { const f32x4 y = (f32x4){bflo(yw[q][j].x), bfhi(yw[q][j].x), bflo(yw[q][j].y), bfhi(yw[q][j].y)}; v[q][j] = v[q][j] + c1[j] * (y * rstd1);
                ss += (v[q][j][0] * v[q][j][0] + v[q][j][1] * v[q][j][1]) + (v[q][j][2] * v[q][j][2] + v[q][j][3] * v[q][j][3]);
                u32x2 xw; xw.x = pk2(v[q][j][0], v[q][j][1]); xw.y = pk2(v[q][j][2], v[q][j][3]); *(u32x2*)(F.X1B + (size_t)row * DM + 4 * (F.lane + 64 * j)) = xw; }
            const float rstd2 = 1.0f / sqrtf(wave_sum(ss) * (1.0f / DM) + EPS);
#pragma unroll
            for (int j = 0; j < 4; ++j) { const f32x4 o = v[q][j] * rstd2 * cA[j] + cB[j]; u32x2 wv; wv.x = pk2(o[0], o[1]); wv.y = pk2(o[2], o[3]); *(u32x2*)(F.H + (size_t)row * DM + 4 * (F.lane + 64 * j)) = wv; } } }
    }
}
__device__ __forceinline__ void ph10_final(const Frame& F) {
    const int gw = blockIdx.x * 8 + F.wave, NGW = F.G * 8;
    int curb = -1; f32x4 c2[4];
#pragma unroll
    for (int j = 0; j < 4; ++j) c2[j] = (f32x4){0.f, 0.f, 0.f, 0.f};
    for (int row0 = gw; row0 < MLAT; row0 += 2 * NGW) {
        const int nr = (row0 + NGW < MLAT) ? 2 : 1;
        u32x2 xw[2][4], dw[2][4]; float sp2[2];
#pragma unroll
        for (int q = 0; q < 2; ++q) { const int row = (q < nr) ? row0 + q * NGW : row0;
#pragma unroll
            for (int j = 0; j < 4; ++j) { xw[q][j] = *((const u32x2*)(F.X1B + (size_t)row * DM) + F.lane + 64 * j); dw[q][j] = *((const u32x2*)(F.DOWN + (size_t)row * DM) + F.lane + 64 * j); }
            sp2[q] = F.lane < 16 ? F.SSQ2[(size_t)row * 16 + F.lane] : 0.f; }
#pragma unroll
        for (int q = 0; q < 2; ++q) { if (q < nr) { const int row = row0 + q * NGW; const int b = row >> 13;
            const float sq2 = wave_sum(sp2[q]);
            if (b != curb) { curb = b;
#pragma unroll
                for (int j = 0; j < 4; ++j) { const int col = 4 * (F.lane + 64 * j); const float* mb = F.MOD + b * NMOD; c2[j] = *(const f32x4*)(mb + 5 * DM + col) * *(const f32x4*)(F.g_post_ffn + col); } }
            const float rstd2 = 1.0f / sqrtf(sq2 * (1.0f / DM) + EPS);
#pragma unroll
            for (int j = 0; j < 4; ++j) { const f32x4 x1 = (f32x4){bflo(xw[q][j].x), bfhi(xw[q][j].x), bflo(xw[q][j].y), bfhi(xw[q][j].y)}, d = (f32x4){bflo(dw[q][j].x), bfhi(dw[q][j].x), bflo(dw[q][j].y), bfhi(dw[q][j].y)};
                const f32x4 o = x1 + c2[j] * (d * rstd2); __builtin_nontemporal_store(o, (f32x4*)(F.out + (size_t)row * DM) + F.lane + 64 * j); } } }
    }
}

struct Args { const float* in[20]; float* out; unsigned char* ws; int ph_lo, ph_hi; };
constexpr int NPHASES = 11;

__global__ void __launch_bounds__(NTHREADS, 2) mk_fwd(Args args) {
    extern __shared__ __attribute__((aligned(16))) unsigned char lds[];
    cg::grid_group grid = cg::this_grid();
    Frame F;
    F.lds = lds; F.tid = threadIdx.x; F.lane = F.tid & 63; F.wave = __builtin_amdgcn_readfirstlane(F.tid >> 6); F.G = gridDim.x;
    F.x = args.in[0]; F.c = args.in[1]; F.ctx = args.in[2]; F.c_ctx = args.in[3]; F.w_mod = args.in[4]; F.b_mod = args.in[5]; F.g_pre_mix = args.in[6]; F.g_post_mix = args.in[7];
    F.g_pre_ffn = args.in[8]; F.g_post_ffn = args.in[9]; F.w_in = args.in[10]; F.rpb = args.in[11]; F.wa2_f = args.in[12]; F.ba_f = args.in[13]; F.wa2_b = args.in[14]; F.ba_b = args.in[15];
    F.gla_norm = args.in[16]; F.w_out = args.in[17]; F.w_gu = args.in[18]; F.w_down = args.in[19]; F.out = args.out;
    unsigned char* ws = args.ws;
    F.MOD = (float*)(ws + WS_MOD); F.ROPE = (float*)(ws + WS_ROPE); F.DEC = (float*)(ws + WS_DEC); F.SSQ1 = (float*)(ws + WS_SSQ1); F.SSQ2 = (float*)(ws + WS_SSQ2);
    F.WMAIN = (bf16*)(ws + WS_WMAIN); F.WV = (bf16*)(ws + WS_WV); F.WOUT = (bf16*)(ws + WS_WOUT); F.WGU = (bf16*)(ws + WS_WGU); F.WDOWN = (bf16*)(ws + WS_WDOWN);
    F.H = (bf16*)(ws + WS_H); F.P1 = (bf16*)(ws + WS_P1); F.VT = (bf16*)(ws + WS_VT); F.KV = (bf16*)(ws + WS_KV); F.MIX = (bf16*)(ws + WS_MIX); F.Y = (bf16*)(ws + WS_Y); F.ACT = (bf16*)(ws + WS_ACT); F.DOWN = (bf16*)(ws + WS_DOWN); F.X1B = (bf16*)(ws + WS_X1B);
    PG8_LAS unsigned char* glds = (PG8_LAS unsigned char*)lds;
    const int lo = args.ph_lo, hi = args.ph_hi;
    volatile unsigned* MISC = (volatile unsigned*)(lds + LDS_BYTES - 128);
    if (F.tid < 32) MISC[F.tid] = 0u;
    __syncthreads();
    XcdBarrier xbar = xcd_barrier_post((unsigned*)(ws + WS_CTL) + 4096, MISC + 8);
#define IN(k) (lo <= (k) && (k) < hi)
#define REP(k) ((MK_REP_PHASE == (k)) ? 2 : 1)
#define SEAM(k) do { if (IN(k) && IN((k) + 1)) { if ((k) < MK_CG_SEAMS) grid.sync(); else xcd_barrier(xbar); } } while (0)

    if (IN(0)) for (int rep = 0; rep < REP(0); ++rep) ph0_mod(F);
    SEAM(0);
    if (IN(1)) for (int rep = 0; rep < REP(1); ++rep) ph1_rows(F);
    SEAM(1);
    if (IN(2)) for (int rep = 0; rep < REP(2); ++rep) {
        pg8::Gemm g1{F.H, F.WMAIN, MTOT, LDP, DM}, g2{F.WV, F.H, 1024, MTOT, DM};
        pg8::DualOrder S; S.o1.init(g1, F.G, (int)blockIdx.x); S.o2.init(g2, F.G, (int)blockIdx.x); S.G = F.G; S.c = (int)blockIdx.x;
        pg8::EpiDual E{pg8::EpiStore{F.P1, MTOT}, pg8::EpiStoreBlk{F.VT, 1024}};
        pg8::gemm_phase<pg8::EpiDual, pg8::DualOrder, true, true>(glds, g1, S, E);
        ph2_tail_weights(F, S.o1.nwg + S.o2.nwg);
    }
    SEAM(2);
    if (IN(3)) { for (int rep = 0; rep < REP(3); ++rep) ph3_gla_kv(F); for (int rep = 0; rep < REP(11); ++rep) ph5_na(F); }
    SEAM(3);
    if (IN(4)) ph4_gla_scan(F);
    if (MK_REP_PHASE == 4) { xcd_barrier(xbar); ph3_gla_kv(F); xcd_barrier(xbar); ph4_gla_scan(F); }
    SEAM(4);
    if (IN(5)) { for (int rep = 0; rep < REP(5); ++rep) ph5_gla_out(F); }
    SEAM(5);
    if (IN(6)) for (int rep = 0; rep < REP(6); ++rep) { pg8::Gemm g{F.MIX, F.WOUT, MLAT, DM, DM}; pg8::StaticOrder S; S.init(g, F.G, (int)blockIdx.x); pg8::EpiStoreSsq E{F.Y, DM, F.SSQ1};
        pg8::gemm_phase<pg8::EpiStoreSsq, pg8::StaticOrder, true, true>(glds, g, S, E); }
    SEAM(6);
    if (IN(7)) for (int rep = 0; rep < REP(7); ++rep) ph7_mid(F);
    SEAM(7);
    if (IN(8)) for (int rep = 0; rep < REP(8); ++rep) { pg8::Gemm g{F.H, F.WGU, MLAT, 2 * FFN, DM}; pg8::StaticOrder S; S.init(g, F.G, (int)blockIdx.x); pg8::EpiSwiglu E{F.ACT, FFN};
        pg8::gemm_phase<pg8::EpiSwiglu, pg8::StaticOrder, true, true>(glds, g, S, E); }
    SEAM(8);
    if (IN(9)) for (int rep = 0; rep < REP(9); ++rep) { pg8::Gemm g{F.ACT, F.WDOWN, MLAT, DM, FFN}; pg8::StaticOrder S; S.init(g, F.G, (int)blockIdx.x, 1); pg8::EpiStoreSsq E{F.DOWN, DM, F.SSQ2};
        pg8::gemm_phase<pg8::EpiStoreSsq, pg8::StaticOrder, true, true>(glds, g, S, E); }
    SEAM(9);
    if (IN(10)) for (int rep = 0; rep < REP(10); ++rep) ph10_final(F);
#undef IN
#undef SEAM
#undef REP
}

extern "C" void kernel_launch(void* const* d_in, const int* in_sizes, int n_in, void* d_out, int out_size, void* d_ws, size_t ws_size, hipStream_t stream) {
    static int grid = 0;
    if (grid == 0) {
        if (n_in != 20 || in_sizes[0] != MLAT * DM || out_size != MLAT * DM || ws_size < WS_END) { fprintf(stderr, "kernel_launch: unexpected shapes (n_in %d, in0 %d, out %d, ws %zu)\n", n_in, n_in > 0 ? in_sizes[0] : -1, out_size, ws_size); grid = -1; return; }
        int dev = 0, cus = 0, per_cu = 0;
        if (hipGetDevice(&dev) != hipSuccess || hipDeviceGetAttribute(&cus, hipDeviceAttributeMultiprocessorCount, dev) != hipSuccess) { fprintf(stderr, "kernel_launch: device query failed\n"); grid = -1; return; }
        if (hipFuncSetAttribute((const void*)mk_fwd, hipFuncAttributeMaxDynamicSharedMemorySize, LDS_BYTES) != hipSuccess) { fprintf(stderr, "kernel_launch: hipFuncSetAttribute failed\n"); grid = -1; return; }
        if (hipOccupancyMaxActiveBlocksPerMultiprocessor(&per_cu, (const void*)mk_fwd, NTHREADS, LDS_BYTES) != hipSuccess || per_cu < 1) { fprintf(stderr, "kernel_launch: occupancy query says %d blocks per CU\n", per_cu); (void)hipGetLastError(); grid = -1; return; }
        grid = cus;
    }
    if (grid < 0) return;
    if (hipMemsetAsync((char*)d_ws + WS_CTL, 0, CTL_ZERO_BYTES, stream) != hipSuccess) { fprintf(stderr, "kernel_launch: hipMemsetAsync failed\n"); return; }
    Args a{};
    for (int i = 0; i < 20; ++i) a.in[i] = (const float*)d_in[i];
    a.out = (float*)d_out; a.ws = (unsigned char*)d_ws;
#if MK_PER_PHASE
    for (int p = 0; p < NPHASES; ++p) { a.ph_lo = p; a.ph_hi = p + 1; void* kargs[] = {&a};
        hipError_t e = hipLaunchCooperativeKernel((const void*)mk_fwd, dim3(grid), dim3(NTHREADS), kargs, LDS_BYTES, stream);
        if (e != hipSuccess) { fprintf(stderr, "kernel_launch: launch of phase %d failed: %s\n", p, hipGetErrorString(e)); break; } }
#else
    a.ph_lo = 0; a.ph_hi = NPHASES; void* kargs[] = {&a};
    hipError_t e = hipLaunchCooperativeKernel((const void*)mk_fwd, dim3(grid), dim3(NTHREADS), kargs, LDS_BYTES, stream);
    if (e != hipSuccess) fprintf(stderr, "kernel_launch: cooperative launch failed: %s (grid %d)\n", hipGetErrorString(e), grid);
#endif
}
```

Before: 2.057 ms.

## Fold log2e scaling into weights, cache modulation vectors in LDS, drop SSQ epilogues

Several unrelated micro-optimisations in the fused persistent kernel. Gate and SwiGLU weights are pre-scaled by log2(e) or ln2 during transposition so exp2/log2 intrinsics can replace expf/logf. Gate weight tables and rope tables are built once by idle blocks into global scratch rather than per block. Per-batch adaLN coefficients are staged in LDS. GEMM epilogues no longer compute partial sum-of-squares; the norm consumers recompute them from the bf16 outputs. Also includes a faster gate prefix-sum shuffle, an rsq intrinsic, and unrolled w_mod loads, with some risk from the approximate intrinsics and changed rounding.

```diff
diff --git a/kernel.hip b/kernel.hip
--- a/kernel.hip
+++ b/kernel.hip
@@ -87,6 +87,21 @@
     EpiStore e0; EpiStoreBlk e1;
     __device__ __forceinline__ void operator()(const f32x4 (&acc)[2][2][4][2], const Unit& u, int wr, int wc, int fr, int fq) const { if (u.kind == 0) e0(acc, u, wr, wc, fr, fq); else e1(acc, u, wr, wc, fr, fq); }
 };
+struct EpiStoreRM {
+    static constexpr bool PERM = true, AFTER_DRAIN = false;
+    bf16_t* O; int ldc;
+    __device__ __forceinline__ void operator()(const f32x4 (&acc)[2][2][4][2], const Unit& u, int wr, int wc, int fr, int fq) const {
+        const int row0 = u.pm * BM + wr * 64 + fr, col0 = u.pn * BM + wc * 32 + 8 * fq;
+#pragma unroll
+        for (int ai = 0; ai < 2; ++ai)
+#pragma unroll
+            for (int m = 0; m < 4; ++m) { const int row = row0 + ai * HALF + m * 16; bf16_t* rowp = O + (size_t)row * ldc + col0;
+#pragma unroll
+                for (int bj = 0; bj < 2; ++bj) { const f32x4 v0 = acc[ai][bj][m][0], v1 = acc[ai][bj][m][1];
+                    u32x4 w; w.x = cvt_pk_bf16(v0[0], v0[1]); w.y = cvt_pk_bf16(v0[2], v0[3]); w.z = cvt_pk_bf16(v1[0], v1[1]); w.w = cvt_pk_bf16(v1[2], v1[3]);
+                    *(u32x4*)(rowp + bj * HALF) = w; } }
+    }
+};
 struct EpiStoreSsq {
     static constexpr bool PERM = true, AFTER_DRAIN = false;
     bf16_t* O; int ldc; float* ssq;
@@ -117,7 +132,7 @@
 #pragma unroll
                 for (int n = 0; n < 2; ++n)
 #pragma unroll
-                    for (int i = 0; i < 4; ++i) { const float g = acc[ai][0][m][n][i], uu = acc[ai][1][m][n][i]; a[n * 4 + i] = g * __builtin_amdgcn_rcpf(1.0f + __expf(-g)) * uu; }
+                    for (int i = 0; i < 4; ++i) { const float g = acc[ai][0][m][n][i], uu = acc[ai][1][m][n][i]; a[n * 4 + i] = (g * uu) * __builtin_amdgcn_rcpf(1.0f + __builtin_amdgcn_exp2f(-g)); }
                 u32x4 w; w.x = cvt_pk_bf16(a[0], a[1]); w.y = cvt_pk_bf16(a[2], a[3]); w.z = cvt_pk_bf16(a[4], a[5]); w.w = cvt_pk_bf16(a[6], a[7]);
                 *(u32x4*)rowp = w; }
     }
@@ -278,8 +293,8 @@
 constexpr size_t WS_Y = WS_KV;
 constexpr size_t WS_ACT = WS_P1;
 constexpr size_t WS_DOWN = WS_MIX;
-constexpr size_t WS_X1B = 864 * MiB;
-constexpr size_t WS_END = 992 * MiB;
+constexpr size_t WS_X1B = 869 * MiB + 8448;
+constexpr size_t WS_END = 998 * MiB;
 static_assert(WS_P1 + (size_t)MTOT * LDP * 2 <= WS_VT && WS_VT + (size_t)1024 * MTOT * 2 <= WS_KV && WS_KV + (size_t)64 * NCH * 128 * 64 * 2 <= WS_DEC, "ws map");
 static_assert(WS_ACT + (size_t)MLAT * FFN * 2 <= WS_KV && WS_H + (size_t)MTOT * DM * 2 <= WS_P1 && WS_MIX + (size_t)MLAT * DM * 2 <= WS_END, "ws map 2");
 
@@ -298,7 +313,7 @@
     return v;
 }
 __device__ __forceinline__ void unpack8(const u32x4 w, float (&o)[8]) { o[0] = bflo(w.x); o[1] = bfhi(w.x); o[2] = bflo(w.y); o[3] = bfhi(w.y); o[4] = bflo(w.z); o[5] = bfhi(w.z); o[6] = bflo(w.w); o[7] = bfhi(w.w); }
-__device__ __forceinline__ float logsig16(float z) { return (fminf(z, 0.f) - __logf(1.0f + __expf(-fabsf(z)))) * (1.0f / 16.0f); }
+__device__ __forceinline__ float logsig16(float z) { return (fminf(z, 0.f) - __builtin_amdgcn_logf(1.0f + __builtin_amdgcn_exp2f(-fabsf(z)))) * (1.0f / 16.0f); }
 
 #define XB_TMO      128
 #define XB_XCNT(j)  (256  + 64 * (j))
@@ -373,7 +388,7 @@
 __device__ __forceinline__ void ph0_mod(const Frame& F) {
     float* S = (float*)F.lds;
     float* PART = S + 9 * 1024;
-    for (int i = F.tid; i < 9 * 1024; i += NTHREADS) { const int r = i >> 10, k = i & 1023; const float v = r < 8 ? F.c[r * 1024 + k] : F.c_ctx[k]; S[i] = v / (1.0f + expf(-v)); }
+    for (int i = F.tid; i < 9 * 1024; i += NTHREADS) { const int r = i >> 10, k = i & 1023; const float v = r < 8 ? F.c[r * 1024 + k] : F.c_ctx[k]; S[i] = v * __builtin_amdgcn_rcpf(1.0f + __expf(-v)); }
     __syncthreads();
     for (int cgp = blockIdx.x; cgp < 256; cgp += F.G) {
         const int n0 = cgp * 24, cgi = F.tid % 6, ks = F.tid / 6;
@@ -383,7 +398,11 @@
 #pragma unroll
             for (int j = 0; j < 4; ++j) acc[r][j] = 0.f;
         if (ks < 85) {
-            for (int k = ks; k < 1024; k += 85) { const f32x4 w = *(const f32x4*)(F.w_mod + (size_t)k * NMOD + n0 + 4 * cgi);
+            f32x4 wv[13];
+#pragma unroll
+            for (int i = 0; i < 13; ++i) { const int k = ks + 85 * i; wv[i] = (k < 1024) ? *(const f32x4*)(F.w_mod + (size_t)k * NMOD + n0 + 4 * cgi) : (f32x4){0.f, 0.f, 0.f, 0.f}; }
+#pragma unroll
+            for (int i = 0; i < 13; ++i) { const int k = (ks + 85 * i < 1024) ? ks + 85 * i : 1023; const f32x4 w = wv[i];
 #pragma unroll
                 for (int r = 0; r < 9; ++r) { const float s = S[r * 1024 + k]; acc[r][0] += s * w[0]; acc[r][1] += s * w[1]; acc[r][2] += s * w[2]; acc[r][3] += s * w[3]; } }
 #pragma unroll
@@ -395,15 +414,11 @@
         if (F.tid < 216) { const int r = F.tid / 24, col = F.tid % 24; float s = 0.f; for (int k2 = 0; k2 < 85; ++k2) s += PART[(k2 * 9 + r) * 24 + col]; F.MOD[r * NMOD + n0 + col] = s + F.b_mod[n0 + col]; }
         __syncthreads();
     }
-    for (int i = blockIdx.x * NTHREADS + F.tid; i < 128 * 16; i += F.G * NTHREADS) {
-        const int pos = i >> 4, ii = i & 15; const float inv = (float)pow(10000.0, -(double)ii / 16.0); const float ang = (float)pos * inv;
-        F.ROPE[i] = (float)cos((double)ang); F.ROPE[2048 + i] = (float)sin((double)ang);
-    }
-}
-
-__device__ __forceinline__ void transpose_item(const float* W, int ldn, int k0, int nsrc0, bf16* WT, int ldk, int drow0, float* scr, int lane) {
-#pragma unroll 8
-    for (int i = 0; i < 32; ++i) { const int kk = 2 * i + (lane >> 5); scr[kk * 33 + (lane & 31)] = W[(size_t)(k0 + kk) * ldn + nsrc0 + (lane & 31)]; }
+}
+
+__device__ __forceinline__ void transpose_item(const float* W, int ldn, int k0, int nsrc0, bf16* WT, int ldk, int drow0, float* scr, int lane, float scale = 1.0f) {
+#pragma unroll
+    for (int i = 0; i < 32; ++i) { const int kk = 2 * i + (lane >> 5); scr[kk * 33 + (lane & 31)] = W[(size_t)(k0 + kk) * ldn + nsrc0 + (lane & 31)] * scale; }
     __builtin_amdgcn_wave_barrier();
     const int c = lane & 7;
 #pragma unroll
@@ -415,11 +430,28 @@
 constexpr int TI_MAIN = 16 * 65, TI_V = 16 * 32, TI_OUT = 16 * 32, TI_GU = 16 * 176, TI_DOWN = 44 * 32, TI_ALL = TI_MAIN + TI_V + TI_OUT + TI_GU + TI_DOWN;
 __device__ __forceinline__ void transpose_dispatch(const Frame& F, int it, float* scr) {
     int r = it;
-    if (r < TI_MAIN) { const int kb = r / 65, nb = r % 65, dr = nb * 32; const int sc = dr < 1024 ? dr : (dr < 1536 ? dr + 512 : dr + 1024); transpose_item(F.w_in, 3104, kb * 64, sc, F.WMAIN, DM, dr, scr, F.lane); return; } r -= TI_MAIN;
+    if (r < TI_MAIN) { const int kb = r / 65, nb = r % 65, dr = nb * 32; const int sc = dr < 1024 ? dr : (dr < 1536 ? dr + 512 : dr + 1024); transpose_item(F.w_in, 3104, kb * 64, sc, F.WMAIN, DM, dr, scr, F.lane, (dr >= CGR && dr < CAF) ? 1.4426950408889634f : 1.0f); return; } r -= TI_MAIN;
     if (r < TI_V) { const int kb = r / 32, nb = r % 32, dr = nb * 32; const int sc = dr < 512 ? dr + 1024 : dr + 1536; transpose_item(F.w_in, 3104, kb * 64, sc, F.WV, DM, dr, scr, F.lane); return; } r -= TI_V;
     if (r < TI_OUT) { const int kb = r / 32, nb = r % 32; transpose_item(F.w_out, DM, kb * 64, nb * 32, F.WOUT, DM, nb * 32, scr, F.lane); return; } r -= TI_OUT;
-    if (r < TI_GU) { const int kb = r / 176, nb = r % 176, dr = nb * 32, pn = dr >> 8, jj = dr & 255; const int sc = jj < 128 ? 128 * pn + jj : FFN + 128 * pn + (jj - 128); transpose_item(F.w_gu, 2 * FFN, kb * 64, sc, F.WGU, DM, dr, scr, F.lane); return; } r -= TI_GU;
+    if (r < TI_GU) { const int kb = r / 176, nb = r % 176, dr = nb * 32, pn = dr >> 8, jj = dr & 255; const int sc = jj < 128 ? 128 * pn + jj : FFN + 128 * pn + (jj - 128); transpose_item(F.w_gu, 2 * FFN, kb * 64, sc, F.WGU, DM, dr, scr, F.lane, jj < 128 ? 1.4426950408889634f : 0.6931471805599453f); return; } r -= TI_GU;
     { const int kb = r / 32, nb = r % 32; transpose_item(F.w_down, DM, kb * 64, nb * 32, F.WDOWN, FFN, nb * 32, scr, F.lane); }
+}
+__device__ __forceinline__ u32x4* gate_wb_global(const Frame& F) { return (u32x4*)((unsigned char*)F.ROPE + 65536); }
+__device__ __forceinline__ float* gate_bias_global(const Frame& F) { return (float*)((unsigned char*)F.ROPE + 65536 + 32768); }
+__device__ __forceinline__ void build_small_tables(const Frame& F, int rank, int nidle) {
+    for (int t = rank; t < 9; t += nidle) {
+        if (t < 4) { const int i = t * NTHREADS + F.tid;
+            const int pos = i >> 4, ii = i & 15; const float inv = (float)pow(10000.0, -(double)ii / 16.0); const float ang = (float)pos * inv;
+            F.ROPE[i] = (float)cos((double)ang); F.ROPE[2048 + i] = (float)sin((double)ang);
+        } else if (t < 8) { const int e = (t - 4) * NTHREADS + F.tid; const int ln = e & 63, dt = (e >> 6) & 3, dirh = e >> 8, fq = ln >> 4, dd = ln & 15; const float* wa = (dirh >> 2) ? F.wa2_b : F.wa2_f; const int hh = dirh & 3;
+            u32x4 v = (u32x4){0u, 0u, 0u, 0u};
+            if (fq < 2) { float tt[8];
+#pragma unroll
+                for (int jj = 0; jj < 8; ++jj) tt[jj] = wa[(8 * fq + jj) * 256 + hh * 64 + 16 * dt + dd] * 1.4426950408889634f;
+                v.x = pk2(tt[0], tt[1]); v.y = pk2(tt[2], tt[3]); v.z = pk2(tt[4], tt[5]); v.w = pk2(tt[6], tt[7]); }
+            gate_wb_global(F)[e] = v;
+        } else { const int dh = F.tid >> 6, dd = F.tid & 63; gate_bias_global(F)[F.tid] = ((dh >> 2) ? F.ba_b : F.ba_f)[(dh & 3) * 64 + dd] * 1.4426950408889634f; }
+    }
 }
 __device__ __forceinline__ void ph2_tail_weights(const Frame& F, int nunits) {
     const int nfull = nunits % F.G, c = (int)blockIdx.x;
@@ -428,9 +460,17 @@
     if (rank < 0) return;
     float* scr = (float*)(F.lds + F.wave * 16384);
     for (int it = TI_MAIN + TI_V + rank * 8 + F.wave; it < TI_ALL; it += nidle * 8) transpose_dispatch(F, it, scr);
+    build_small_tables(F, rank, nidle);
 }
 __device__ __forceinline__ void ph1_rows(const Frame& F) {
     const int gw = blockIdx.x * 8 + F.wave, NGW = F.G * 8;
+    float* CA = (float*)F.lds; float* CB = CA + 9 * DM;
+    { f32x4 m0[5], m1[5], gp[5];
+#pragma unroll
+      for (int k = 0; k < 5; ++k) { int i4 = F.tid + k * NTHREADS; i4 = i4 < 9 * 256 ? i4 : 0; const int bb = i4 >> 8, col = 4 * (i4 & 255); m0[k] = *(const f32x4*)(F.MOD + bb * NMOD + col); m1[k] = *(const f32x4*)(F.MOD + bb * NMOD + DM + col); gp[k] = *(const f32x4*)(F.g_pre_mix + col); }
+#pragma unroll
+      for (int k = 0; k < 5; ++k) { const int i4 = F.tid + k * NTHREADS; if (i4 < 9 * 256) { *(f32x4*)(CA + 4 * i4) = gp[k] * (m1[k] + 1.0f); *(f32x4*)(CB + 4 * i4) = m0[k]; } } }
+    __syncthreads();
     int curb = -1; f32x4 cA[4], cB[4];
 #pragma unroll
     for (int j = 0; j < 4; ++j) { cA[j] = (f32x4){0.f, 0.f, 0.f, 0.f}; cB[j] = cA[j]; }
@@ -447,12 +487,12 @@
             for (int j = 0; j < 4; ++j) ss += (v[q][j][0] * v[q][j][0] + v[q][j][1] * v[q][j][1]) + (v[q][j][2] * v[q][j][2] + v[q][j][3] * v[q][j][3]);
             if (b != curb) { curb = b;
 #pragma unroll
-                for (int j = 0; j < 4; ++j) { const int col = 4 * (F.lane + 64 * j); const f32x4 g = *(const f32x4*)(F.g_pre_mix + col), sh = *(const f32x4*)(F.MOD + b * NMOD + col), sc = *(const f32x4*)(F.MOD + b * NMOD + DM + col);
-                    cA[j] = g * (sc + 1.0f); cB[j] = sh; } }
-            const float rstd = 1.0f / sqrtf(wave_sum(ss) * (1.0f / DM) + EPS);
+                for (int j = 0; j < 4; ++j) { const int o = b * DM + 4 * (F.lane + 64 * j); cA[j] = *(const f32x4*)(CA + o); cB[j] = *(const f32x4*)(CB + o); } }
+            const float rstd = __builtin_amdgcn_rsqf(wave_sum(ss) * (1.0f / DM) + EPS);
 #pragma unroll
             for (int j = 0; j < 4; ++j) { const f32x4 o = v[q][j] * rstd * cA[j] + cB[j]; u32x2 w; w.x = pk2(o[0], o[1]); w.y = pk2(o[2], o[3]); *(u32x2*)(F.H + (size_t)row * DM + 4 * (F.lane + 64 * j)) = w; } } }
     }
+    __syncthreads();
     float* scr = (float*)(F.lds + F.wave * 16384);
     for (int it = gw; it < TI_MAIN + TI_V; it += NGW) transpose_dispatch(F, it, scr);
     for (int i = blockIdx.x * NTHREADS + F.tid; i < 224 * 1024 / 8; i += F.G * NTHREADS) *((u32x4*)(F.WMAIN + (size_t)2080 * DM) + i) = (u32x4){0u, 0u, 0u, 0u};
@@ -471,30 +511,32 @@
         for (int j = 0; j < 8; ++j) o[j] = a[j];
         return; }
     float p[8]; unpack8(part, p);
-    const bool first = (dc & 3) < 2;
+    const float sg = ((dc & 3) < 2) ? -1.0f : 1.0f;
     const float cs[8] = {R.c0[0], R.c0[1], R.c0[2], R.c0[3], R.c1[0], R.c1[1], R.c1[2], R.c1[3]}, sn[8] = {R.s0[0], R.s0[1], R.s0[2], R.s0[3], R.s1[0], R.s1[1], R.s1[2], R.s1[3]};
 #pragma unroll
-    for (int j = 0; j < 8; ++j) o[j] = first ? (a[j] * cs[j] - p[j] * sn[j]) : (p[j] * sn[j] + a[j] * cs[j]);
+    for (int j = 0; j < 8; ++j) o[j] = __builtin_fmaf(p[j], sn[j] * sg, a[j] * cs[j]);
 }
 __device__ __forceinline__ void stage_gate_weights(const Frame& F, u32x4* WB, float* BAS) {
-    for (int e = F.tid; e < 2048; e += NTHREADS) { const int ln = e & 63, dt = (e >> 6) & 3, dirh = e >> 8, fq = ln >> 4, dd = ln & 15; const float* wa = (dirh >> 2) ? F.wa2_b : F.wa2_f; const int hh = dirh & 3;
-        u32x4 v = (u32x4){0u, 0u, 0u, 0u};
-        if (fq < 2) { float t[8];
-#pragma unroll
-            for (int jj = 0; jj < 8; ++jj) t[jj] = wa[(8 * fq + jj) * 256 + hh * 64 + 16 * dt + dd];
-            v.x = pk2(t[0], t[1]); v.y = pk2(t[2], t[3]); v.z = pk2(t[4], t[5]); v.w = pk2(t[6], t[7]); }
-        WB[e] = v; }
-    { const int dh = F.tid >> 6, dd = F.tid & 63; BAS[F.tid] = ((dh >> 2) ? F.ba_b : F.ba_f)[(dh & 3) * 64 + dd]; }
-}
-
-__device__ __forceinline__ void gate_cum16(const bf16x8 (&a)[2][2], const bf16x8 wb, float ba, int dir, int lane, float (&r)[2][8], float& bend) {
-    const int fq = lane >> 4, dl = lane & 15;
+    const u32x4* WBG = gate_wb_global(F);
+#pragma unroll
+    for (int k = 0; k < 2048 / NTHREADS; ++k) WB[F.tid + k * NTHREADS] = WBG[F.tid + k * NTHREADS];
+    BAS[F.tid] = gate_bias_global(F)[F.tid];
+}
+
+__device__ __forceinline__ void gate_mfma4(const bf16x8 (&a)[2][2], const bf16x8 wb, f32x4 (&z)[2][2]) {
 #pragma unroll
     for (int h2 = 0; h2 < 2; ++h2)
 #pragma unroll
-        for (int t = 0; t < 2; ++t) { const f32x4 z = __builtin_amdgcn_mfma_f32_16x16x32_bf16(a[h2][t], wb, (f32x4){0.f, 0.f, 0.f, 0.f}, 0, 0, 0);
-#pragma unroll
-            for (int q = 0; q < 4; ++q) r[h2][4 * t + q] = logsig16(z[q] + ba); }
+        for (int t = 0; t < 2; ++t) z[h2][t] = __builtin_amdgcn_mfma_f32_16x16x32_bf16(a[h2][t], wb, (f32x4){0.f, 0.f, 0.f, 0.f}, 0, 0, 0);
+}
+__device__ __forceinline__ void gate_cum16(const f32x4 (&z)[2][2], float ba, int dir, int lane, float (&r)[2][8], float& bend) {
+    const int fq = lane >> 4;
+#pragma unroll
+    for (int h2 = 0; h2 < 2; ++h2)
+#pragma unroll
+        for (int t = 0; t < 2; ++t)
+#pragma unroll
+            for (int q = 0; q < 4; ++q) r[h2][4 * t + q] = logsig16(z[h2][t][q] + ba);
     if (dir == 0) {
 #pragma unroll
         for (int h2 = 0; h2 < 2; ++h2)
@@ -507,13 +549,13 @@
             for (int i = 6; i >= 0; --i) r[h2][i] += r[h2][i + 1];
     }
     const float T0 = dir ? r[0][0] : r[0][7], T1 = dir ? r[1][0] : r[1][7];
-    float t0[4], t1[4];
-#pragma unroll
-    for (int k = 0; k < 4; ++k) { t0[k] = __shfl(T0, dl + 16 * k); t1[k] = __shfl(T1, dl + 16 * k); }
-    const float s0 = (t0[0] + t0[1]) + (t0[2] + t0[3]), s1 = (t1[0] + t1[1]) + (t1[2] + t1[3]);
-    float o0 = 0.f, o1 = 0.f;
-#pragma unroll
-    for (int k = 0; k < 4; ++k) { const bool in = dir ? (k > fq) : (k < fq); o0 += in ? t0[k] : 0.f; o1 += in ? t1[k] : 0.f; }
+    const float a0 = __shfl_xor(T0, 16), a1 = __shfl_xor(T1, 16);
+    const float p0 = T0 + a0, p1 = T1 + a1;
+    const float q0 = __shfl_xor(p0, 32), q1 = __shfl_xor(p1, 32);
+    const float s0 = p0 + q0, s1 = p1 + q1;
+    const bool lo1 = (fq & 1) != 0, lo2 = (fq & 2) != 0;
+    float o0 = dir ? ((lo1 ? 0.f : a0) + (lo2 ? 0.f : q0)) : ((lo1 ? a0 : 0.f) + (lo2 ? q0 : 0.f));
+    float o1 = dir ? ((lo1 ? 0.f : a1) + (lo2 ? 0.f : q1)) : ((lo1 ? a1 : 0.f) + (lo2 ? q1 : 0.f));
     if (dir == 0) o1 += s0; else o0 += s1;
     bend = s0 + s1;
 #pragma unroll
@@ -526,9 +568,8 @@
     bf16* KETB = KETF + 64 * 72;
     u32x4* WB = (u32x4*)(KETB + 64 * 72);
     float* BAS = (float*)(WB + 2048);
+    float* RT = BAS + 512;
     const int tid = F.tid, lane = F.lane, w = F.wave;
-    stage_gate_weights(F, WB, BAS);
-    __syncthreads();
     const int c = tid >> 3, dc = tid & 7, pdc = rope_partner(dc), fr = lane & 15, fq = lane >> 4;
     auto geom = [&](int it, int& h, int& ch, int& tok0, bool& isctx, size_t& itf, size_t& itb) {
         const int n = it % NCH, bh = it / NCH; h = bh & 3; const int b = bh >> 2;
@@ -538,35 +579,41 @@
         itf = (size_t)(bh * 2) * NCH + n; itb = (size_t)(bh * 2 + 1) * NCH + nb;
     };
     const int gdir = w >> 2, gdt = w & 3, gd = 16 * gdt + fr, gkap = 8 * (fr >> 2) + (fr & 3);
-    u32x4 pkm, pkp; RopeCS pcs; bf16x8 pbv[2], pga[2][2];
+    u32x4 pkm, pkp; bf16x8 pbv[2], pga[2][2];
+    const unsigned okm = (unsigned)(p1_off(c, CGK + 8 * dc) * 2), okp = (unsigned)(p1_off(c, CGK + 8 * pdc) * 2), oga = (unsigned)(p1_off(gkap, CAF + 16 * gdir + 8 * (fq & 1)) * 2);
+    const unsigned ovt = (unsigned)((w * 512 + fq * 128 + fr * 8) * 2), okv = (unsigned)(((16 * w + fr) * 64 + 8 * fq) * 2);
+    const char* P1c = (const char*)F.P1; const char* VTc = (const char*)F.VT; char* KVc = (char*)F.KV;
     auto issue_a = [&](int it) { int h, ch, tok0; bool isctx; size_t itf, itb; geom(it, h, ch, tok0, isctx, itf, itb);
-        pkm = *(const u32x4*)(F.P1 + p1_off(tok0 + c, CGK + h * 64 + 8 * dc)); pkp = *(const u32x4*)(F.P1 + p1_off(tok0 + c, CGK + h * 64 + 8 * pdc));
+        const char* bk = P1c + ((size_t)tok0 * 256 + h * 64) * 2;
+        pkm = *(const u32x4*)(bk + okm); pkp = *(const u32x4*)(bk + okp);
+        const char* ba = P1c + (size_t)tok0 * 512;
 #pragma unroll
         for (int h2 = 0; h2 < 2; ++h2)
 #pragma unroll
-            for (int t = 0; t < 2; ++t) pga[h2][t] = *(const bf16x8*)(F.P1 + p1_off(tok0 + 32 * h2 + gkap + 4 * t, CAF + 16 * gdir + 8 * (fq & 1)));
-        rope_cs_issue(F.ROPE, dc, ch, c, pcs); };
+            for (int t = 0; t < 2; ++t) pga[h2][t] = *(const bf16x8*)(ba + (h2 * 32 + t * 4) * 512 + oga);
+        };
     auto issue_c = [&](int it) { int h, ch, tok0; bool isctx; size_t itf, itb; geom(it, h, ch, tok0, isctx, itf, itb);
-        pbv[0] = *(const bf16x8*)(F.VT + vt_off(512 + h * 128 + 16 * w + fr, tok0 + 8 * fq)); pbv[1] = *(const bf16x8*)(F.VT + vt_off(512 + h * 128 + 16 * w + fr, tok0 + 32 + 8 * fq)); };
+        const char* bv = VTc + ((size_t)((tok0 >> 5) * 64 + 32 + 8 * h) * 512) * 2;
+        pbv[0] = *(const bf16x8*)(bv + ovt); pbv[1] = *(const bf16x8*)(bv + 64 * 512 * 2 + ovt); };
     const int NIT = 32 * NCH;
     if ((int)blockIdx.x < NIT) { issue_a(blockIdx.x); issue_c(blockIdx.x); }
+    stage_gate_weights(F, WB, BAS);
+#pragma unroll
+    for (int k = 0; k < 2; ++k) ((f32x4*)RT)[tid + k * NTHREADS] = ((const f32x4*)F.ROPE)[tid + k * NTHREADS];
+    __syncthreads();
     for (int it = blockIdx.x; it < NIT; it += F.G) {
         int h, ch, tok0; bool isctx; size_t itf, itb; geom(it, h, ch, tok0, isctx, itf, itb);
         const int itn = (it + F.G < NIT) ? it + F.G : it;
         float gr_[2][8], bend;
         {
             float k8[8];
+            RopeCS pcs; rope_cs_issue(RT, dc, ch, c, pcs);
             rope_apply(pkm, pkp, pcs, dc, !isctx, k8);
             *(f32x4*)(KF + c * 68 + 8 * dc) = (f32x4){k8[0], k8[1], k8[2], k8[3]}; *(f32x4*)(KF + c * 68 + 8 * dc + 4) = (f32x4){k8[4], k8[5], k8[6], k8[7]};
-            const bf16x8 zero = (bf16x8){0, 0, 0, 0, 0, 0, 0, 0};
-            bf16x8 ga[2][2];
-#pragma unroll
-            for (int h2 = 0; h2 < 2; ++h2)
-#pragma unroll
-                for (int t = 0; t < 2; ++t) ga[h2][t] = (fq < 2) ? pga[h2][t] : zero;
+            const bf16x8 wb = __builtin_bit_cast(bf16x8, WB[((gdir * 4 + h) * 4 + gdt) * 64 + lane]); const float ba = BAS[(gdir * 4 + h) * 64 + gd];
+            f32x4 gz[2][2]; gate_mfma4(pga, wb, gz);
             issue_a(itn);
-            const bf16x8 wb = __builtin_bit_cast(bf16x8, WB[((gdir * 4 + h) * 4 + gdt) * 64 + lane]); const float ba = BAS[(gdir * 4 + h) * 64 + gd];
-            gate_cum16(ga, wb, ba, gdir, lane, gr_, bend);
+            gate_cum16(gz, ba, gdir, lane, gr_, bend);
         }
         __syncthreads();
         {
@@ -574,15 +621,15 @@
 #pragma unroll
             for (int h2 = 0; h2 < 2; ++h2) { float ke[8];
 #pragma unroll
-                for (int i = 0; i < 8; ++i) ke[i] = KF[(32 * h2 + 8 * fq + i) * 68 + gd] * __expf(bend - gr_[h2][i]);
+                for (int i = 0; i < 8; ++i) ke[i] = KF[(32 * h2 + 8 * fq + i) * 68 + gd] * __builtin_amdgcn_exp2f(bend - gr_[h2][i]);
                 u32x4 o; o.x = pk2(ke[0], ke[1]); o.y = pk2(ke[2], ke[3]); o.z = pk2(ke[4], ke[5]); o.w = pk2(ke[6], ke[7]);
                 *(u32x4*)(KET + gd * 72 + 32 * h2 + 8 * fq) = o; }
-            if (fq == 0) F.DEC[(gdir ? itb : itf) * 64 + gd] = __expf(bend);
+            if (fq == 0) F.DEC[(gdir ? itb : itf) * 64 + gd] = __builtin_amdgcn_exp2f(bend);
         }
         __syncthreads();
         {
             const bf16x8 bv0 = pbv[0], bv1 = pbv[1];
-            bf16* dstf = F.KV + (itf * 128 + 16 * w + fr) * 64 + 8 * fq; bf16* dstb = F.KV + (itb * 128 + 16 * w + fr) * 64 + 8 * fq;
+            bf16* dstf = (bf16*)(KVc + itf * (128 * 64 * 2) + okv); bf16* dstb = (bf16*)(KVc + itb * (128 * 64 * 2) + okv);
             const int kapr = 8 * (fr >> 2) + (fr & 3);
 #pragma unroll
             for (int p = 0; p < 2; ++p) { f32x4 af_[2], ab_[2];
@@ -602,21 +649,35 @@
 }
 
 __device__ __forceinline__ void ph4_gla_scan(const Frame& F) {
-    constexpr int UB = 12;
+    constexpr int UB = 22, NBAT = NCH / UB;
+    static_assert(NBAT * UB == NCH && (NBAT & 1) == 0, "scan batching");
+    float* DECs = (float*)F.lds;
     for (int idx = blockIdx.x * NTHREADS + F.tid; idx < 64 * 2048; idx += F.G * NTHREADS) {
         const int seq = idx >> 11, within = idx & 2047, e = within >> 4, d = 4 * (within & 15);
-        bf16* p = F.KV + ((size_t)seq * NCH * 128 + e) * 64 + d; const float* dp = F.DEC + (size_t)seq * NCH * 64 + d;
+        bf16* p = F.KV + ((size_t)seq * NCH * 128 + e) * 64 + d;
+        __syncthreads();
+        { const f32x4* src = (const f32x4*)(F.DEC + (size_t)seq * NCH * 64); for (int i = F.tid; i < NCH * 16; i += NTHREADS) ((f32x4*)DECs)[i] = src[i]; }
+        u32x2 kvA[UB], kvB[UB];
+#pragma unroll
+        for (int u = 0; u < UB; ++u) kvA[u] = *(const u32x2*)(p + (size_t)u * 128 * 64);
+        __syncthreads();
         float s0 = 0.f, s1 = 0.f, s2 = 0.f, s3 = 0.f;
-        for (int n0 = 0; n0 < NCH; n0 += UB) {
-            u32x2 kv[UB]; f32x4 dc[UB];
-#pragma unroll
-            for (int u = 0; u < UB; ++u) { kv[u] = *(const u32x2*)(p + (size_t)(n0 + u) * 128 * 64); dc[u] = *(const f32x4*)(dp + (n0 + u) * 64); }
-#pragma unroll
-            for (int u = 0; u < UB; ++u) {
+        auto run = [&](int n0, const u32x2 (&kv)[UB]) {
+#pragma unroll
+            for (int u = 0; u < UB; ++u) { const f32x4 dc = *(const f32x4*)(DECs + (n0 + u) * 64 + d);
                 u32x2 o; o.x = pk2(s0, s1); o.y = pk2(s2, s3); *(u32x2*)(p + (size_t)(n0 + u) * 128 * 64) = o;
-                s0 = dc[u][0] * s0 + bflo(kv[u].x); s1 = dc[u][1] * s1 + bfhi(kv[u].x); s2 = dc[u][2] * s2 + bflo(kv[u].y); s3 = dc[u][3] * s3 + bfhi(kv[u].y); }
-        }
-    }
+                s0 = dc[0] * s0 + bflo(kv[u].x); s1 = dc[1] * s1 + bfhi(kv[u].x); s2 = dc[2] * s2 + bflo(kv[u].y); s3 = dc[3] * s3 + bfhi(kv[u].y); } };
+        for (int n0 = 0; n0 < NCH; n0 += 2 * UB) {
+#pragma unroll
+            for (int u = 0; u < UB; ++u) kvB[u] = *(const u32x2*)(p + (size_t)(n0 + UB + u) * 128 * 64);
+            run(n0, kvA);
+            if (n0 + 2 * UB < NCH) {
+#pragma unroll
+                for (int u = 0; u < UB; ++u) kvA[u] = *(const u32x2*)(p + (size_t)(n0 + 2 * UB + u) * 128 * 64); }
+            run(n0 + UB, kvB);
+        }
+    }
+    __syncthreads();
 }
 
 __device__ __forceinline__ void ph5_gla_out(const Frame& F) {
@@ -631,50 +692,54 @@
     u32x4* WB = (u32x4*)(AT + 64 * 72);
     float* BAS = (float*)(WB + 2048);
     float* GN = BAS + 512;
+    float* RT = GN + 512;
     const int tid = F.tid, lane = F.lane, w = F.wave, fr = lane & 15, fq = lane >> 4;
-    stage_gate_weights(F, WB, BAS);
-    GN[tid] = F.gla_norm[tid];
-    __syncthreads();
     const int c = tid >> 3, dc = tid & 7, pdc = rope_partner(dc);
     const int gdir = w >> 2, gdt = w & 3, gd = 16 * gdt + fr, gkap = 8 * (fr >> 2) + (fr & 3);
-    u32x4 pqm, pqp, pkm, pkp; RopeCS pcs; u32x2 pgr[4]; bf16x8 pav[2], pasf[2], pasb[2], pga[2][2];
+    u32x4 pqm, pqp, pkm, pkp; u32x2 pgr[4]; bf16x8 pav[2], pasf[2], pasb[2], pga[2][2];
+    const unsigned oqm = (unsigned)(p1_off(c, CGQ + 8 * dc) * 2), oqp = (unsigned)(p1_off(c, CGQ + 8 * pdc) * 2), okm = (unsigned)(p1_off(c, CGK + 8 * dc) * 2), okp = (unsigned)(p1_off(c, CGK + 8 * pdc) * 2);
+    const unsigned oga = (unsigned)(p1_off(gkap, CAF + 16 * gdir + 8 * (fq & 1)) * 2), ogr = (unsigned)(p1_off(fr, CGR + 16 * w + 4 * fq) * 2);
+    const unsigned ovt = (unsigned)((w * 512 + fq * 128 + fr * 8) * 2), okv = (unsigned)(((16 * w + fr) * 64 + 8 * fq) * 2);
+    const char* P1c = (const char*)F.P1; const char* VTc = (const char*)F.VT; const char* KVc = (const char*)F.KV;
     auto issue_a = [&](int it) { const int j = it & 127, h = (it >> 7) & 3, b = it >> 9; const int tok0 = b * SEQ + 64 * j;
-        pqm = *(const u32x4*)(F.P1 + p1_off(tok0 + c, CGQ + h * 64 + 8 * dc)); pqp = *(const u32x4*)(F.P1 + p1_off(tok0 + c, CGQ + h * 64 + 8 * pdc));
-        pkm = *(const u32x4*)(F.P1 + p1_off(tok0 + c, CGK + h * 64 + 8 * dc)); pkp = *(const u32x4*)(F.P1 + p1_off(tok0 + c, CGK + h * 64 + 8 * pdc));
+        const char* bq = P1c + ((size_t)tok0 * 256 + h * 64) * 2;
+        pqm = *(const u32x4*)(bq + oqm); pqp = *(const u32x4*)(bq + oqp); pkm = *(const u32x4*)(bq + okm); pkp = *(const u32x4*)(bq + okp);
+        const char* ba = P1c + (size_t)tok0 * 512;
 #pragma unroll
         for (int h2 = 0; h2 < 2; ++h2)
 #pragma unroll
-            for (int t = 0; t < 2; ++t) pga[h2][t] = *(const bf16x8*)(F.P1 + p1_off(tok0 + 32 * h2 + gkap + 4 * t, CAF + 16 * gdir + 8 * (fq & 1)));
-        rope_cs_issue(F.ROPE, dc, j, c, pcs);
-#pragma unroll
-        for (int ct = 0; ct < 4; ++ct) pgr[ct] = *(const u32x2*)(F.P1 + p1_off(tok0 + 16 * ct + fr, CGR + h * 128 + 16 * w + 4 * fq)); };
+            for (int t = 0; t < 2; ++t) pga[h2][t] = *(const bf16x8*)(ba + (h2 * 32 + t * 4) * 512 + oga);
+        const char* bg = P1c + (((size_t)(h >> 1) * MTOT + tok0) * 256 + 128 * (h & 1)) * 2;
+#pragma unroll
+        for (int ct = 0; ct < 4; ++ct) pgr[ct] = *(const u32x2*)(bg + ct * 16 * 512 + ogr); };
     auto issue_e = [&](int it) { const int j = it & 127, h = (it >> 7) & 3, b = it >> 9; const int tok0 = b * SEQ + 64 * j;
         const int seqf = (b * 4 + h) * 2, seqb = seqf + 1;
-        const bf16* vrow = F.VT + vt_off(512 + h * 128 + 16 * w + fr, tok0 + 8 * fq); const bf16* vrow1 = F.VT + vt_off(512 + h * 128 + 16 * w + fr, tok0 + 32 + 8 * fq);
-        const bf16* sfp = F.KV + (((size_t)seqf * NCH + 4 + j) * 128 + 16 * w + fr) * 64 + 8 * fq;
-        const bf16* sbp = F.KV + (((size_t)seqb * NCH + 4 + (127 - j)) * 128 + 16 * w + fr) * 64 + 8 * fq;
-        pav[0] = *(const bf16x8*)vrow; pav[1] = *(const bf16x8*)vrow1; pasf[0] = *(const bf16x8*)sfp; pasf[1] = *(const bf16x8*)(sfp + 32); pasb[0] = *(const bf16x8*)sbp; pasb[1] = *(const bf16x8*)(sbp + 32); };
+        const char* bv = VTc + ((size_t)((tok0 >> 5) * 64 + 32 + 8 * h) * 512) * 2;
+        const char* bsf = KVc + ((size_t)(seqf * NCH + 4 + j) * 128 * 64) * 2; const char* bsb = KVc + ((size_t)(seqb * NCH + 4 + (127 - j)) * 128 * 64) * 2;
+        pav[0] = *(const bf16x8*)(bv + ovt); pav[1] = *(const bf16x8*)(bv + 64 * 512 * 2 + ovt);
+        pasf[0] = *(const bf16x8*)(bsf + okv); pasf[1] = *(const bf16x8*)(bsf + 64 + okv); pasb[0] = *(const bf16x8*)(bsb + okv); pasb[1] = *(const bf16x8*)(bsb + 64 + okv); };
     const int NIT = NB * 4 * 128;
     if ((int)blockIdx.x < NIT) { issue_a(blockIdx.x); issue_e(blockIdx.x); }
+    stage_gate_weights(F, WB, BAS);
+    GN[tid] = F.gla_norm[tid] * 0.6931471805599453f;
+#pragma unroll
+    for (int k = 0; k < 2; ++k) ((f32x4*)RT)[tid + k * NTHREADS] = ((const f32x4*)F.ROPE)[tid + k * NTHREADS];
+    __syncthreads();
     for (int it = blockIdx.x; it < NIT; it += F.G) {
         const int j = it & 127, h = (it >> 7) & 3, b = it >> 9;
         const int tok0 = b * SEQ + 64 * j;
         const int itn = (it + F.G < NIT) ? it + F.G : it;
         float q8[8], k8[8]; u32x2 gr[4];
         {
+            RopeCS pcs; rope_cs_issue(RT, dc, j, c, pcs);
             rope_apply(pqm, pqp, pcs, dc, true, q8);
             rope_apply(pkm, pkp, pcs, dc, true, k8);
 #pragma unroll
             for (int ct = 0; ct < 4; ++ct) gr[ct] = pgr[ct];
-            const bf16x8 zero = (bf16x8){0, 0, 0, 0, 0, 0, 0, 0};
-            bf16x8 ga[2][2];
-#pragma unroll
-            for (int h2 = 0; h2 < 2; ++h2)
-#pragma unroll
-                for (int t = 0; t < 2; ++t) ga[h2][t] = (fq < 2) ? pga[h2][t] : zero;
+            const bf16x8 wb = __builtin_bit_cast(bf16x8, WB[((gdir * 4 + h) * 4 + gdt) * 64 + lane]); const float ba = BAS[(gdir * 4 + h) * 64 + gd];
+            f32x4 gz[2][2]; gate_mfma4(pga, wb, gz);
             issue_a(itn);
-            const bf16x8 wb = __builtin_bit_cast(bf16x8, WB[((gdir * 4 + h) * 4 + gdt) * 64 + lane]); const float ba = BAS[(gdir * 4 + h) * 64 + gd];
-            float r[2][8], bend; gate_cum16(ga, wb, ba, gdir, lane, r, bend);
+            float r[2][8], bend; gate_cum16(gz, ba, gdir, lane, r, bend);
             float* BC = gdir ? BCB : BCF;
 #pragma unroll
             for (int h2 = 0; h2 < 2; ++h2)
@@ -687,7 +752,7 @@
             const float bf[8] = {f0[0], f0[1], f0[2], f0[3], f1[0], f1[1], f1[2], f1[3]}, bb[8] = {b0[0], b0[1], b0[2], b0[3], b1[0], b1[1], b1[2], b1[3]};
             float qf[8], kf[8], qb[8], kb[8];
 #pragma unroll
-            for (int i = 0; i < 8; ++i) { qf[i] = q8[i] * __expf(bf[i]) * 0.125f; kf[i] = k8[i] * __expf(-bf[i]); qb[i] = q8[i] * __expf(bb[i]) * 0.125f; kb[i] = k8[i] * __expf(-bb[i]); }
+            for (int i = 0; i < 8; ++i) { qf[i] = q8[i] * __builtin_amdgcn_exp2f(bf[i]) * 0.125f; kf[i] = k8[i] * __builtin_amdgcn_exp2f(-bf[i]); qb[i] = q8[i] * __builtin_amdgcn_exp2f(bb[i]) * 0.125f; kb[i] = k8[i] * __builtin_amdgcn_exp2f(-bb[i]); }
             u32x4 o;
             o.x = pk2(qf[0], qf[1]); o.y = pk2(qf[2], qf[3]); o.z = pk2(qf[4], qf[5]); o.w = pk2(qf[6], qf[7]); *(u32x4*)(QDF + c * 72 + 8 * dc) = o;
             o.x = pk2(kf[0], kf[1]); o.y = pk2(kf[2], kf[3]); o.z = pk2(kf[4], kf[5]); o.w = pk2(kf[6], kf[7]); *(u32x4*)(KIF + c * 72 + 8 * dc) = o;
@@ -699,31 +764,48 @@
             const int ct = w & 3, sp = w >> 2;
             const bf16x8 bqf0 = *(const bf16x8*)(QDF + (16 * ct + fr) * 72 + 8 * fq), bqf1 = *(const bf16x8*)(QDF + (16 * ct + fr) * 72 + 32 + 8 * fq);
             const bf16x8 bqb0 = *(const bf16x8*)(QDB + (16 * ct + fr) * 72 + 8 * fq), bqb1 = *(const bf16x8*)(QDB + (16 * ct + fr) * 72 + 32 + 8 * fq);
-#pragma unroll
-            for (int t = 0; t < 2; ++t) { const int st = 2 * sp + t;
-                f32x4 af = (f32x4){0.f, 0.f, 0.f, 0.f}, ab = af;
-                af = __builtin_amdgcn_mfma_f32_16x16x32_bf16(*(const bf16x8*)(KIF + (16 * st + fr) * 72 + 8 * fq), bqf0, af, 0, 0, 0);
-                af = __builtin_amdgcn_mfma_f32_16x16x32_bf16(*(const bf16x8*)(KIF + (16 * st + fr) * 72 + 32 + 8 * fq), bqf1, af, 0, 0, 0);
-                ab = __builtin_amdgcn_mfma_f32_16x16x32_bf16(*(const bf16x8*)(KIB + (16 * st + fr) * 72 + 8 * fq), bqb0, ab, 0, 0, 0);
-                ab = __builtin_amdgcn_mfma_f32_16x16x32_bf16(*(const bf16x8*)(KIB + (16 * st + fr) * 72 + 32 + 8 * fq), bqb1, ab, 0, 0, 0);
-                const int cc = 16 * ct + fr, s0 = 16 * st + 4 * fq; float tt[4];
-#pragma unroll
-                for (int r = 0; r < 4; ++r) { const int s = s0 + r; tt[r] = (s <= cc ? af[r] : 0.f) + (s >= cc ? ab[r] : 0.f); }
-                u32x2 o; o.x = pk2(tt[0], tt[1]); o.y = pk2(tt[2], tt[3]); *(u32x2*)(AT + cc * 72 + s0) = o; }
+            bf16x8 kf_[2][2], kb_[2][2];
+#pragma unroll
+            for (int t = 0; t < 2; ++t) { const int ro = (16 * (2 * sp + t) + fr) * 72 + 8 * fq;
+                kf_[t][0] = *(const bf16x8*)(KIF + ro); kf_[t][1] = *(const bf16x8*)(KIF + ro + 32); kb_[t][0] = *(const bf16x8*)(KIB + ro); kb_[t][1] = *(const bf16x8*)(KIB + ro + 32); }
+            f32x4 af[2], ab[2];
+#pragma unroll
+            for (int t = 0; t < 2; ++t) { const f32x4 z = (f32x4){0.f, 0.f, 0.f, 0.f};
+                af[t] = __builtin_amdgcn_mfma_f32_16x16x32_bf16(kf_[t][0], bqf0, z, 0, 0, 0); ab[t] = __builtin_amdgcn_mfma_f32_16x16x32_bf16(kb_[t][0], bqb0, z, 0, 0, 0); }
+#pragma unroll
+            for (int t = 0; t < 2; ++t) { af[t] = __builtin_amdgcn_mfma_f32_16x16x32_bf16(kf_[t][1], bqf1, af[t], 0, 0, 0); ab[t] = __builtin_amdgcn_mfma_f32_16x16x32_bf16(kb_[t][1], bqb1, ab[t], 0, 0, 0); }
+            u32x2 ow[2]; const int cc = 16 * ct + fr;
+#pragma unroll
+            for (int t = 0; t < 2; ++t) { const int s0 = 16 * (2 * sp + t) + 4 * fq; float tt[4];
+#pragma unroll
+                for (int r = 0; r < 4; ++r) { const int s = s0 + r; tt[r] = (s <= cc ? af[t][r] : 0.f) + (s >= cc ? ab[t][r] : 0.f); }
+                ow[t].x = pk2(tt[0], tt[1]); ow[t].y = pk2(tt[2], tt[3]); }
+#pragma unroll
+            for (int t = 0; t < 2; ++t) *(u32x2*)(AT + cc * 72 + 16 * (2 * sp + t) + 4 * fq) = ow[t];
         }
         __syncthreads();
         f32x4 o4[4];
         {
-#pragma unroll
-            for (int ct = 0; ct < 4; ++ct) { f32x4 acc = (f32x4){0.f, 0.f, 0.f, 0.f};
-#pragma unroll
-                for (int ks = 0; ks < 2; ++ks) {
-                    acc = __builtin_amdgcn_mfma_f32_16x16x32_bf16(pav[ks], *(const bf16x8*)(AT + (16 * ct + fr) * 72 + 32 * ks + 8 * fq), acc, 0, 0, 0);
-                    acc = __builtin_amdgcn_mfma_f32_16x16x32_bf16(pasf[ks], *(const bf16x8*)(QDF + (16 * ct + fr) * 72 + 32 * ks + 8 * fq), acc, 0, 0, 0);
-                    acc = __builtin_amdgcn_mfma_f32_16x16x32_bf16(pasb[ks], *(const bf16x8*)(QDB + (16 * ct + fr) * 72 + 32 * ks + 8 * fq), acc, 0, 0, 0); }
-                o4[ct] = acc;
-                float p = (acc[0] * acc[0] + acc[1] * acc[1]) + (acc[2] * acc[2] + acc[3] * acc[3]); p += __shfl_xor(p, 16); p += __shfl_xor(p, 32);
-                if (fq == 0) SS[w * 64 + 16 * ct + fr] = p; }
+            float pp[4];
+#pragma unroll
+            for (int cp = 0; cp < 2; ++cp) {
+                bf16x8 ba[2][2], bf_[2][2], bb_[2][2];
+#pragma unroll
+                for (int u = 0; u < 2; ++u)
+#pragma unroll
+                    for (int ks = 0; ks < 2; ++ks) { const int ro = (16 * (2 * cp + u) + fr) * 72 + 32 * ks + 8 * fq;
+                        ba[u][ks] = *(const bf16x8*)(AT + ro); bf_[u][ks] = *(const bf16x8*)(QDF + ro); bb_[u][ks] = *(const bf16x8*)(QDB + ro); }
+#pragma unroll
+                for (int u = 0; u < 2; ++u) { const f32x4 z = (f32x4){0.f, 0.f, 0.f, 0.f};
+                    f32x4 c0 = __builtin_amdgcn_mfma_f32_16x16x32_bf16(pav[0], ba[u][0], z, 0, 0, 0), c1 = __builtin_amdgcn_mfma_f32_16x16x32_bf16(pasf[0], bf_[u][0], z, 0, 0, 0), c2 = __builtin_amdgcn_mfma_f32_16x16x32_bf16(pasb[0], bb_[u][0], z, 0, 0, 0);
+                    c0 = __builtin_amdgcn_mfma_f32_16x16x32_bf16(pav[1], ba[u][1], c0, 0, 0, 0); c1 = __builtin_amdgcn_mfma_f32_16x16x32_bf16(pasf[1], bf_[u][1], c1, 0, 0, 0); c2 = __builtin_amdgcn_mfma_f32_16x16x32_bf16(pasb[1], bb_[u][1], c2, 0, 0, 0);
+                    const f32x4 acc = (c0 + c1) + c2; o4[2 * cp + u] = acc;
+                    pp[2 * cp + u] = (acc[0] * acc[0] + acc[1] * acc[1]) + (acc[2] * acc[2] + acc[3] * acc[3]); } }
+            { const bool lo1 = (fq & 1) != 0, lo2 = (fq & 2) != 0;
+              const float v0 = (lo1 ? pp[1] : pp[0]) + __shfl_xor(lo1 ? pp[0] : pp[1], 16);
+              const float v1 = (lo1 ? pp[3] : pp[2]) + __shfl_xor(lo1 ? pp[2] : pp[3], 16);
+              const float tv = (lo2 ? v1 : v0) + __shfl_xor(lo2 ? v0 : v1, 32);
+              SS[(16 * fq + fr) * 8 + w] = tv; }
             issue_e(itn);
         }
         __syncthreads();
@@ -732,17 +814,20 @@
 #pragma unroll
             for (int ct = 0; ct < 4; ++ct) { const int cc = 16 * ct + fr; float tot = 0.f;
 #pragma unroll
-                for (int w2 = 0; w2 < 8; ++w2) tot += SS[w2 * 64 + cc];
-                const float rs = 1.0f / sqrtf(tot * (1.0f / 128.0f) + EPS);
+                for (int w2 = 0; w2 < 2; ++w2) { const f32x4 t4 = *(const f32x4*)(SS + cc * 8 + 4 * w2); tot += (t4[0] + t4[1]) + (t4[2] + t4[3]); }
+                const float rs = __builtin_amdgcn_rsqf(tot * (1.0f / 128.0f) + EPS);
                 const float g[4] = {bflo(gr[ct].x), bfhi(gr[ct].x), bflo(gr[ct].y), bfhi(gr[ct].y)}; float y[4];
 #pragma unroll
-                for (int r = 0; r < 4; ++r) y[r] = o4[ct][r] * rs * gn[r] * (g[r] * __builtin_amdgcn_rcpf(1.0f + __expf(-g[r])));
+                for (int r = 0; r < 4; ++r) y[r] = o4[ct][r] * rs * gn[r] * (g[r] * __builtin_amdgcn_rcpf(1.0f + __builtin_amdgcn_exp2f(-g[r])));
                 u32x2 o; o.x = pk2(y[0], y[1]); o.y = pk2(y[2], y[3]); *(u32x2*)(F.MIX + (size_t)(tok0 + cc) * DM + 512 + h * 128 + 16 * w + 4 * fq) = o; }
         }
-        __syncthreads();
-    }
-}
-
+    }
+    __syncthreads();
+}
+
+__device__ __forceinline__ float vmax2(float a, float b) { return __builtin_amdgcn_fmed3f(a, b, __builtin_inff()); }
+__device__ __forceinline__ float vmax8(const float (&v)[8]) { return vmax2(vmax2(vmax2(v[0], v[1]), vmax2(v[2], v[3])), vmax2(vmax2(v[4], v[5]), vmax2(v[6], v[7]))); }
+__device__ __forceinline__ float vmax3(float a, float b, float c) { float r; asm("v_max3_f32 %0, %1, %2, %3" : "=v"(r) : "v"(a), "v"(b), "v"(c)); return r; }
 __device__ __forceinline__ void ph5_na(const Frame& F) {
     constexpr int NT = 4;
     constexpr float LOG2E = 1.4426950408889634f, QS = 0.125f * LOG2E;
@@ -760,14 +845,15 @@
 #pragma unroll
     for (int e = 0; e < 8; ++e) { const int kc = kc0 + 8 * fq + e; if (kc >= cs && kc < cs + 16) cmask |= 1u << e; }
     const int dc0 = kc0 + 8 * fq - c + 15;
-    int dcc[8];
-#pragma unroll
-    for (int e = 0; e < 8; ++e) { const int t = dc0 + e; dcc[e] = t < 0 ? 0 : (t > 30 ? 30 : t); }
     const float NEG_INF = -__builtin_inff();
     const int ipw = (1024 + F.G - 1) / F.G;
     int cur_bh = -1;
     for (int it = blockIdx.x * ipw; it < (blockIdx.x + 1) * ipw && it < 1024; ++it) {
         const int rg = it & 15, bh = it >> 4, head = bh & 7, b = bh >> 3;
+        const int rA = 8 * rg + 4 * sub;
+        bf16x8 qt[NT][2];
+#pragma unroll
+        for (int nt = 0; nt < NT; ++nt) { const bf16* qp = F.P1 + p1_off(b * SEQ + (rA + nt) * 64 + c, CQ + head * 64 + 8 * fq); qt[nt][0] = *(const bf16x8*)qp; qt[nt][1] = *(const bf16x8*)(qp + 32); }
         if (bh != cur_bh) {
             cur_bh = bh;
             __syncthreads();
@@ -780,47 +866,69 @@
             if (tid < 465) RPB[tid] = F.rpb[head * 465 + tid] * LOG2E;
             __syncthreads();
         }
-        const int rA = 8 * rg + 4 * sub;
         {
-            bf16x8 qt[NT][2];
-#pragma unroll
-            for (int nt = 0; nt < NT; ++nt) { const bf16* qp = F.P1 + p1_off(b * SEQ + (rA + nt) * 64 + c, CQ + head * 64 + 8 * fq); qt[nt][0] = *(const bf16x8*)qp; qt[nt][1] = *(const bf16x8*)(qp + 32); }
 #pragma unroll
             for (int nt = 0; nt < NT; ++nt)
 #pragma unroll
-                for (int ks = 0; ks < 2; ++ks) *(bf16x8*)(QSw + (nt * 16 + qi) * 64 + 8 * ((4 * ks + fq) ^ (qi & 7))) = qt[nt][ks];
-        }
-        float m[NT], l[NT]; f32x4 O[4][NT];
-#pragma unroll
-        for (int nt = 0; nt < NT; ++nt) { m[nt] = NEG_INF; l[nt] = 0.f;
+                for (int ks = 0; ks < 2; ++ks) { float qf[8]; unpack8(__builtin_bit_cast(u32x4, qt[nt][ks]), qf);
+                    u32x4 qw; qw.x = pk2(qf[0] * QS, qf[1] * QS); qw.y = pk2(qf[2] * QS, qf[3] * QS); qw.z = pk2(qf[4] * QS, qf[5] * QS); qw.w = pk2(qf[6] * QS, qf[7] * QS);
+                    *(u32x4*)(QSw + (nt * 16 + qi) * 64 + 8 * ((4 * ks + fq) ^ (qi & 7))) = qw; }
+        }
+        float l[NT]; f32x4 NM[NT], O[4][NT];
+#pragma unroll
+        for (int nt = 0; nt < NT; ++nt) { NM[nt] = (f32x4){0.f, 0.f, 0.f, 0.f}; l[nt] = 0.f;
 #pragma unroll
             for (int dt = 0; dt < 4; ++dt) O[dt][nt] = (f32x4){0.f, 0.f, 0.f, 0.f}; }
-        auto na_tile = [&](int nt, bool local, int kr, const bf16x8 (&kf)[2][2], const bf16x8 (&vf)[4]) {
+        auto na_loadq = [&](int nt, bf16x8 (&q)[2]) { q[0] = *(const bf16x8*)(QSw + (nt * 16 + qi) * 64 + 8 * (fq ^ (qi & 7))); q[1] = *(const bf16x8*)(QSw + (nt * 16 + qi) * 64 + 8 * ((4 + fq) ^ (qi & 7))); };
+        auto na_tile = [&](int nt, bool local, bool first, int kr, const bf16x8 (&kf)[2][2], const bf16x8 (&vf)[4], const bf16x8 (&qq)[2]) {
             const int r = rA + nt;
-            const bf16x8 q0 = *(const bf16x8*)(QSw + (nt * 16 + qi) * 64 + 8 * (fq ^ (qi & 7))), q1 = *(const bf16x8*)(QSw + (nt * 16 + qi) * 64 + 8 * ((4 + fq) ^ (qi & 7)));
-            f32x4 s0 = (f32x4){0.f, 0.f, 0.f, 0.f}, s1 = s0;
-            s0 = __builtin_amdgcn_mfma_f32_16x16x32_bf16(kf[0][0], q0, s0, 0, 0, 0); s0 = __builtin_amdgcn_mfma_f32_16x16x32_bf16(kf[0][1], q1, s0, 0, 0, 0);
-            s1 = __builtin_amdgcn_mfma_f32_16x16x32_bf16(kf[1][0], q0, s1, 0, 0, 0); s1 = __builtin_amdgcn_mfma_f32_16x16x32_bf16(kf[1][1], q1, s1, 0, 0, 0);
+            const bf16x8 q0 = qq[0], q1 = qq[1];
+            f32x4 s0 = __builtin_amdgcn_mfma_f32_16x16x32_bf16(kf[0][0], q0, NM[nt], 0, 0, 0); s0 = __builtin_amdgcn_mfma_f32_16x16x32_bf16(kf[0][1], q1, s0, 0, 0, 0);
+            f32x4 s1 = __builtin_amdgcn_mfma_f32_16x16x32_bf16(kf[1][0], q0, NM[nt], 0, 0, 0); s1 = __builtin_amdgcn_mfma_f32_16x16x32_bf16(kf[1][1], q1, s1, 0, 0, 0);
             float sc[8];
-            if (local) { const float* rp = RPB + (kr - r + 7) * 31; float bias[8];
-#pragma unroll
-                for (int e = 0; e < 8; ++e) bias[e] = rp[dcc[e]];
-#pragma unroll
-                for (int e = 0; e < 8; ++e) { const float a = (e < 4) ? s0[e & 3] : s1[e & 3]; sc[e] = ((cmask >> e) & 1u) ? a * QS + bias[e] : NEG_INF; }
+            if (local) { const float* rp = RPB + (kr - r + 7) * 31 + dc0; float bias[8];
+#pragma unroll
+                for (int e = 0; e < 8; ++e) bias[e] = rp[e];
+#pragma unroll
+                for (int e = 0; e < 8; ++e) { const float a = (e < 4) ? s0[e & 3] : s1[e & 3]; sc[e] = ((cmask >> e) & 1u) ? a + bias[e] : NEG_INF; }
             } else {
 #pragma unroll
-                for (int e = 0; e < 8; ++e) { const float a = (e < 4) ? s0[e & 3] : s1[e & 3]; sc[e] = a * QS; }
+                for (int e = 0; e < 8; ++e) sc[e] = (e < 4) ? s0[e & 3] : s1[e & 3];
             }
-            const float lmax = fmaxf(fmaxf(fmaxf(sc[0], sc[1]), fmaxf(sc[2], sc[3])), fmaxf(fmaxf(sc[4], sc[5]), fmaxf(sc[6], sc[7])));
-            if (!__all(lmax <= m[nt] + 11.0f)) {
-                float mx = fmaxf(lmax, __shfl_xor(lmax, 16)); mx = fmaxf(mx, __shfl_xor(mx, 32));
-                const float mn = fmaxf(m[nt], mx), alpha = __builtin_amdgcn_exp2f(m[nt] - mn); m[nt] = mn; l[nt] *= alpha;
-#pragma unroll
-                for (int dt = 0; dt < 4; ++dt) O[dt][nt] = O[dt][nt] * alpha; }
-            const float mn = m[nt];
-            float p[8], ps = 0.f;
-#pragma unroll
-            for (int e = 0; e < 8; ++e) { p[e] = __builtin_amdgcn_exp2f(sc[e] - mn); ps += p[e]; }
+            float p[8], ps;
+            if (local) {
+                const float lmax = vmax3(vmax3(sc[0], sc[1], sc[2]), vmax3(sc[3], sc[4], sc[5]), vmax3(sc[6], sc[7], sc[7]));
+                if (!__all(lmax <= 11.0f)) {
+                    float mx = fmaxf(lmax, __shfl_xor(lmax, 16)); mx = fmaxf(mx, __shfl_xor(mx, 32));
+                    const float d = fmaxf(mx, 0.f);
+                    NM[nt] = NM[nt] - d;
+#pragma unroll
+                    for (int e = 0; e < 8; ++e) sc[e] -= d;
+                    const float alpha = __builtin_amdgcn_exp2f(-d); l[nt] *= alpha;
+#pragma unroll
+                    for (int dt = 0; dt < 4; ++dt) O[dt][nt] = O[dt][nt] * alpha; }
+#pragma unroll
+                for (int e = 0; e < 8; ++e) p[e] = __builtin_amdgcn_exp2f(sc[e]);
+            } else {
+#pragma unroll
+                for (int e = 0; e < 8; ++e) p[e] = __builtin_amdgcn_exp2f(sc[e]);
+                int im = 0;
+#pragma unroll
+                for (int e = 0; e < 8; ++e) { const int x = __builtin_bit_cast(int, p[e]); im = im > x ? im : x; }
+                if (first || !__all(im <= 0x45000000)) {
+                    const float lmax = vmax8(sc);
+                    float mx = fmaxf(lmax, __shfl_xor(lmax, 16)); mx = fmaxf(mx, __shfl_xor(mx, 32));
+                    const float d = first ? mx : fmaxf(mx, 0.f);
+                    NM[nt] = NM[nt] - d;
+#pragma unroll
+                    for (int e = 0; e < 8; ++e) p[e] = __builtin_amdgcn_exp2f(sc[e] - d);
+                    if (!first) { const float alpha = __builtin_amdgcn_exp2f(-d); l[nt] *= alpha;
+#pragma unroll
+                        for (int dt = 0; dt < 4; ++dt) O[dt][nt] = O[dt][nt] * alpha; } }
+            }
+            ps = p[0];
+#pragma unroll
+            for (int e = 1; e < 8; ++e) ps += p[e];
             l[nt] += ps;
             u32x4 pw; pw.x = pk2(p[0], p[1]); pw.y = pk2(p[2], p[3]); pw.z = pk2(p[4], p[5]); pw.w = pk2(p[6], p[7]);
             const bf16x8 pf = __builtin_bit_cast(bf16x8, pw);
@@ -828,16 +936,6 @@
             for (int dt = 0; dt < 4; ++dt) O[dt][nt] = __builtin_amdgcn_mfma_f32_16x16x32_bf16(vf[dt], pf, O[dt][nt], 0, 0, 0);
             __builtin_amdgcn_sched_barrier(0);
         };
-#pragma unroll 1
-        for (int s = 0; s < 8; ++s) {
-            bf16x8 kf[2][2], vf[4];
-#pragma unroll
-            for (int t = 0; t < 2; ++t) { const bf16* kp = CKs + (32 * s + kap + 4 * t) * 72 + 8 * fq; kf[t][0] = *(const bf16x8*)kp; kf[t][1] = *(const bf16x8*)(kp + 32); }
-#pragma unroll
-            for (int dt = 0; dt < 4; ++dt) vf[dt] = *(const bf16x8*)(CVs + (dt * 16 + qi) * 264 + 32 * s + 8 * fq);
-#pragma unroll
-            for (int nt = 0; nt < NT; ++nt) na_tile(nt, false, 0, kf, vf);
-        }
         const int rsA = (rA - 4 < 0) ? 0 : (rA - 4 > 120 ? 120 : rA - 4);
         const int rlast = rA + NT - 1; const int rsB = (rlast - 4 < 0) ? 0 : (rlast - 4 > 120 ? 120 : rlast - 4);
         const int nloc = rsB + 8 - rsA, slast = nloc - 1;
@@ -846,29 +944,48 @@
 #pragma unroll
             for (int t = 0; t < 2; ++t) { const bf16* kp = F.P1 + p1_off(base_tok + kap + 4 * t, CK + head * 64 + 8 * fq); kf[t][0] = *(const bf16x8*)kp; kf[t][1] = *(const bf16x8*)(kp + 32); }
         };
-        auto na_step = [&](int s, const bf16x8 (&kf)[2][2]) {
-            const int kr = rsA + s; const int base_tok = b * SEQ + kr * 64 + kc0;
-            bf16x8 vf[4];
+        auto na_loadv = [&](int s, bf16x8 (&vf)[4]) {
+            const int base_tok = b * SEQ + (rsA + s) * 64 + kc0;
 #pragma unroll
             for (int dt = 0; dt < 4; ++dt) vf[dt] = *(const bf16x8*)(F.VT + vt_off(head * 64 + dt * 16 + qi, base_tok + 8 * fq));
+        };
+        bf16x8 kfA[2][2], kfB[2][2], vfA[4], vfB[4];
+        na_loadk(0, kfA); na_loadv(0, vfA);
+        bf16x8 qA[2], qB[2];
+        na_loadq(0, qA); na_loadq(1, qB);
+#pragma unroll 1
+        for (int s = 0; s < 8; ++s) {
+            bf16x8 kf[2][2], vf[4];
+#pragma unroll
+            for (int t = 0; t < 2; ++t) { const bf16* kp = CKs + (32 * s + kap + 4 * t) * 72 + 8 * fq; kf[t][0] = *(const bf16x8*)kp; kf[t][1] = *(const bf16x8*)(kp + 32); }
+#pragma unroll
+            for (int dt = 0; dt < 4; ++dt) vf[dt] = *(const bf16x8*)(CVs + (dt * 16 + qi) * 264 + 32 * s + 8 * fq);
+            na_tile(0, false, s == 0, 0, kf, vf, qA); na_loadq(2, qA);
+            na_tile(1, false, s == 0, 0, kf, vf, qB); na_loadq(3, qB);
+            na_tile(2, false, s == 0, 0, kf, vf, qA); na_loadq(0, qA);
+            na_tile(3, false, s == 0, 0, kf, vf, qB); na_loadq(1, qB);
+        }
+        auto na_step = [&](int s, const bf16x8 (&kf)[2][2], const bf16x8 (&vf)[4]) {
+            const int kr = rsA + s;
+            bool fresh = true;
 #pragma unroll
             for (int nt = 0; nt < NT; ++nt) {
                 const int r = rA + nt; const int rs = (r - 4 < 0) ? 0 : (r - 4 > 120 ? 120 : r - 4);
                 if (kr < rs || kr >= rs + 8) continue;
-                na_tile(nt, true, kr, kf, vf);
+                if (fresh) { fresh = false; if (nt & 1) na_loadq(nt, qB); else na_loadq(nt, qA); }
+                if (nt + 1 < NT) { if (nt & 1) na_loadq(nt + 1, qA); else na_loadq(nt + 1, qB); }
+                if (nt & 1) na_tile(nt, true, false, kr, kf, vf, qB); else na_tile(nt, true, false, kr, kf, vf, qA);
             }
         };
-        bf16x8 kfA[2][2], kfB[2][2];
-        na_loadk(0, kfA);
         for (int s = 0; s < slast; s += 2) {
-            na_loadk(s + 1, kfB);
-            na_step(s, kfA);
-            na_loadk((s + 2 < slast) ? s + 2 : slast, kfA);
-            na_step(s + 1, kfB);
-        }
-        if (nloc & 1) na_step(slast, kfA);
-#pragma unroll
-        for (int nt = 0; nt < NT; ++nt) { float lt = l[nt]; lt += __shfl_xor(lt, 16); lt += __shfl_xor(lt, 32); const float inv = 1.0f / lt;
+            na_loadk(s + 1, kfB); na_loadv(s + 1, vfB);
+            na_step(s, kfA, vfA);
+            { const int s2 = (s + 2 < slast) ? s + 2 : slast; na_loadk(s2, kfA); na_loadv(s2, vfA); }
+            na_step(s + 1, kfB, vfB);
+        }
+        if (nloc & 1) na_step(slast, kfA, vfA);
+#pragma unroll
+        for (int nt = 0; nt < NT; ++nt) { float lt = l[nt]; lt += __shfl_xor(lt, 16); lt += __shfl_xor(lt, 32); const float inv = __builtin_amdgcn_rcpf(lt);
             bf16* op = F.MIX + (size_t)(b * SEQ + (rA + nt) * 64 + c) * DM + head * 64 + 4 * fq;
 #pragma unroll
             for (int dt = 0; dt < 4; ++dt) { const f32x4 o = O[dt][nt] * inv; u32x2 ow; ow.x = pk2(o[0], o[1]); ow.y = pk2(o[2], o[3]); *(u32x2*)(op + 16 * dt) = ow; } }
@@ -878,56 +995,73 @@
 
 __device__ __forceinline__ void ph7_mid(const Frame& F) {
     const int gw = blockIdx.x * 8 + F.wave, NGW = F.G * 8;
+    float* C1 = (float*)F.lds; float* CA = C1 + 8 * DM; float* CB = CA + 8 * DM;
+    { f32x4 m2[4], m3[4], m4[4], gp[4], gf[4];
+#pragma unroll
+      for (int k = 0; k < 4; ++k) { const int i4 = F.tid + k * NTHREADS, bb = i4 >> 8, col = 4 * (i4 & 255); const float* mb = F.MOD + bb * NMOD;
+          m2[k] = *(const f32x4*)(mb + 2 * DM + col); m3[k] = *(const f32x4*)(mb + 3 * DM + col); m4[k] = *(const f32x4*)(mb + 4 * DM + col); gp[k] = *(const f32x4*)(F.g_post_mix + col); gf[k] = *(const f32x4*)(F.g_pre_ffn + col); }
+#pragma unroll
+      for (int k = 0; k < 4; ++k) { const int i = 4 * (F.tid + k * NTHREADS); *(f32x4*)(C1 + i) = m2[k] * gp[k]; *(f32x4*)(CA + i) = gf[k] * (m4[k] + 1.0f); *(f32x4*)(CB + i) = m3[k]; } }
+    __syncthreads();
     int curb = -1; f32x4 c1[4], cA[4], cB[4];
 #pragma unroll
     for (int j = 0; j < 4; ++j) { c1[j] = (f32x4){0.f, 0.f, 0.f, 0.f}; cA[j] = c1[j]; cB[j] = c1[j]; }
     for (int row0 = gw; row0 < MLAT; row0 += 2 * NGW) {
         const int nr = (row0 + NGW < MLAT) ? 2 : 1;
-        f32x4 v[2][4]; u32x2 yw[2][4]; float sqp[2];
+        f32x4 v[2][4]; u32x2 yw[2][4];
 #pragma unroll
         for (int q = 0; q < 2; ++q) { const int row = (q < nr) ? row0 + q * NGW : row0;
 #pragma unroll
-            for (int j = 0; j < 4; ++j) { v[q][j] = __builtin_nontemporal_load((const f32x4*)(F.x + (size_t)row * DM) + F.lane + 64 * j); yw[q][j] = *((const u32x2*)(F.Y + (size_t)row * DM) + F.lane + 64 * j); }
-            sqp[q] = F.lane < 16 ? F.SSQ1[(size_t)row * 16 + F.lane] : 0.f; }
+            for (int j = 0; j < 4; ++j) { v[q][j] = __builtin_nontemporal_load((const f32x4*)(F.x + (size_t)row * DM) + F.lane + 64 * j); yw[q][j] = *((const u32x2*)(F.Y + (size_t)row * DM) + F.lane + 64 * j); } }
 #pragma unroll
         for (int q = 0; q < 2; ++q) { if (q < nr) { const int row = row0 + q * NGW; const int b = row >> 13;
-            const float sq1 = wave_sum(sqp[q]);
+            float sy = 0.f;
+#pragma unroll
+            for (int j = 0; j < 4; ++j) { const float y0 = bflo(yw[q][j].x), y1 = bfhi(yw[q][j].x), y2 = bflo(yw[q][j].y), y3 = bfhi(yw[q][j].y); sy += (y0 * y0 + y1 * y1) + (y2 * y2 + y3 * y3); }
+            const float sq1 = wave_sum(sy);
             if (b != curb) { curb = b;
 #pragma unroll
-                for (int j = 0; j < 4; ++j) { const int col = 4 * (F.lane + 64 * j); const float* mb = F.MOD + b * NMOD;
-                    c1[j] = *(const f32x4*)(mb + 2 * DM + col) * *(const f32x4*)(F.g_post_mix + col);
-                    cA[j] = *(const f32x4*)(F.g_pre_ffn + col) * (*(const f32x4*)(mb + 4 * DM + col) + 1.0f); cB[j] = *(const f32x4*)(mb + 3 * DM + col); } }
-            const float rstd1 = 1.0f / sqrtf(sq1 * (1.0f / DM) + EPS);
+                for (int j = 0; j < 4; ++j) { const int o = b * DM + 4 * (F.lane + 64 * j); c1[j] = *(const f32x4*)(C1 + o); cA[j] = *(const f32x4*)(CA + o); cB[j] = *(const f32x4*)(CB + o); } }
+            const float rstd1 = __builtin_amdgcn_rsqf(sq1 * (1.0f / DM) + EPS);
             float ss = 0.f;
 #pragma unroll
             for (int j = 0; j < 4; ++j) { const f32x4 y = (f32x4){bflo(yw[q][j].x), bfhi(yw[q][j].x), bflo(yw[q][j].y), bfhi(yw[q][j].y)}; v[q][j] = v[q][j] + c1[j] * (y * rstd1);
                 ss += (v[q][j][0] * v[q][j][0] + v[q][j][1] * v[q][j][1]) + (v[q][j][2] * v[q][j][2] + v[q][j][3] * v[q][j][3]);
                 u32x2 xw; xw.x = pk2(v[q][j][0], v[q][j][1]); xw.y = pk2(v[q][j][2], v[q][j][3]); *(u32x2*)(F.X1B + (size_t)row * DM + 4 * (F.lane + 64 * j)) = xw; }
-            const float rstd2 = 1.0f / sqrtf(wave_sum(ss) * (1.0f / DM) + EPS);
+            const float rstd2 = __builtin_amdgcn_rsqf(wave_sum(ss) * (1.0f / DM) + EPS);
 #pragma unroll
             for (int j = 0; j < 4; ++j) { const f32x4 o = v[q][j] * rstd2 * cA[j] + cB[j]; u32x2 wv; wv.x = pk2(o[0], o[1]); wv.y = pk2(o[2], o[3]); *(u32x2*)(F.H + (size_t)row * DM + 4 * (F.lane + 64 * j)) = wv; } } }
     }
 }
 __device__ __forceinline__ void ph10_final(const Frame& F) {
     const int gw = blockIdx.x * 8 + F.wave, NGW = F.G * 8;
+    float* C2 = (float*)F.lds;
+    { f32x4 m5[4], gp[4];
+#pragma unroll
+      for (int k = 0; k < 4; ++k) { const int i4 = F.tid + k * NTHREADS, bb = i4 >> 8, col = 4 * (i4 & 255); m5[k] = *(const f32x4*)(F.MOD + bb * NMOD + 5 * DM + col); gp[k] = *(const f32x4*)(F.g_post_ffn + col); }
+#pragma unroll
+      for (int k = 0; k < 4; ++k) *(f32x4*)(C2 + 4 * (F.tid + k * NTHREADS)) = m5[k] * gp[k]; }
+    __syncthreads();
     int curb = -1; f32x4 c2[4];
 #pragma unroll
     for (int j = 0; j < 4; ++j) c2[j] = (f32x4){0.f, 0.f, 0.f, 0.f};
     for (int row0 = gw; row0 < MLAT; row0 += 2 * NGW) {
         const int nr = (row0 + NGW < MLAT) ? 2 : 1;
-        u32x2 xw[2][4], dw[2][4]; float sp2[2];
+        u32x2 xw[2][4], dw[2][4];
 #pragma unroll
         for (int q = 0; q < 2; ++q) { const int row = (q < nr) ? row0 + q * NGW : row0;
 #pragma unroll
-            for (int j = 0; j < 4; ++j) { xw[q][j] = *((const u32x2*)(F.X1B + (size_t)row * DM) + F.lane + 64 * j); dw[q][j] = *((const u32x2*)(F.DOWN + (size_t)row * DM) + F.lane + 64 * j); }
-            sp2[q] = F.lane < 16 ? F.SSQ2[(size_t)row * 16 + F.lane] : 0.f; }
+            for (int j = 0; j < 4; ++j) { xw[q][j] = __builtin_nontemporal_load((const u32x2*)(F.X1B + (size_t)row * DM) + F.lane + 64 * j); dw[q][j] = *((const u32x2*)(F.DOWN + (size_t)row * DM) + F.lane + 64 * j); } }
 #pragma unroll
         for (int q = 0; q < 2; ++q) { if (q < nr) { const int row = row0 + q * NGW; const int b = row >> 13;
-            const float sq2 = wave_sum(sp2[q]);
+            float sd = 0.f;
+#pragma unroll
+            for (int j = 0; j < 4; ++j) { const float d0 = bflo(dw[q][j].x), d1 = bfhi(dw[q][j].x), d2 = bflo(dw[q][j].y), d3 = bfhi(dw[q][j].y); sd += (d0 * d0 + d1 * d1) + (d2 * d2 + d3 * d3); }
+            const float sq2 = wave_sum(sd);
             if (b != curb) { curb = b;
 #pragma unroll
-                for (int j = 0; j < 4; ++j) { const int col = 4 * (F.lane + 64 * j); const float* mb = F.MOD + b * NMOD; c2[j] = *(const f32x4*)(mb + 5 * DM + col) * *(const f32x4*)(F.g_post_ffn + col); } }
-            const float rstd2 = 1.0f / sqrtf(sq2 * (1.0f / DM) + EPS);
+                for (int j = 0; j < 4; ++j) c2[j] = *(const f32x4*)(C2 + b * DM + 4 * (F.lane + 64 * j)); }
+            const float rstd2 = __builtin_amdgcn_rsqf(sq2 * (1.0f / DM) + EPS);
 #pragma unroll
             for (int j = 0; j < 4; ++j) { const f32x4 x1 = (f32x4){bflo(xw[q][j].x), bfhi(xw[q][j].x), bflo(xw[q][j].y), bfhi(xw[q][j].y)}, d = (f32x4){bflo(dw[q][j].x), bfhi(dw[q][j].x), bflo(dw[q][j].y), bfhi(dw[q][j].y)};
                 const f32x4 o = x1 + c2[j] * (d * rstd2); __builtin_nontemporal_store(o, (f32x4*)(F.out + (size_t)row * DM) + F.lane + 64 * j); } } }
@@ -978,16 +1112,16 @@
     SEAM(4);
     if (IN(5)) { for (int rep = 0; rep < REP(5); ++rep) ph5_gla_out(F); }
     SEAM(5);
-    if (IN(6)) for (int rep = 0; rep < REP(6); ++rep) { pg8::Gemm g{F.MIX, F.WOUT, MLAT, DM, DM}; pg8::StaticOrder S; S.init(g, F.G, (int)blockIdx.x); pg8::EpiStoreSsq E{F.Y, DM, F.SSQ1};
-        pg8::gemm_phase<pg8::EpiStoreSsq, pg8::StaticOrder, true, true>(glds, g, S, E); }
+    if (IN(6)) for (int rep = 0; rep < REP(6); ++rep) { pg8::Gemm g{F.MIX, F.WOUT, MLAT, DM, DM}; pg8::StaticOrder S; S.init(g, F.G, (int)blockIdx.x); pg8::EpiStoreRM E{F.Y, DM};
+        pg8::gemm_phase<pg8::EpiStoreRM, pg8::StaticOrder, true, true>(glds, g, S, E); }
     SEAM(6);
     if (IN(7)) for (int rep = 0; rep < REP(7); ++rep) ph7_mid(F);
     SEAM(7);
     if (IN(8)) for (int rep = 0; rep < REP(8); ++rep) { pg8::Gemm g{F.H, F.WGU, MLAT, 2 * FFN, DM}; pg8::StaticOrder S; S.init(g, F.G, (int)blockIdx.x); pg8::EpiSwiglu E{F.ACT, FFN};
         pg8::gemm_phase<pg8::EpiSwiglu, pg8::StaticOrder, true, true>(glds, g, S, E); }
     SEAM(8);
-    if (IN(9)) for (int rep = 0; rep < REP(9); ++rep) { pg8::Gemm g{F.ACT, F.WDOWN, MLAT, DM, FFN}; pg8::StaticOrder S; S.init(g, F.G, (int)blockIdx.x, 1); pg8::EpiStoreSsq E{F.DOWN, DM, F.SSQ2};
-        pg8::gemm_phase<pg8::EpiStoreSsq, pg8::StaticOrder, true, true>(glds, g, S, E); }
+    if (IN(9)) for (int rep = 0; rep < REP(9); ++rep) { pg8::Gemm g{F.ACT, F.WDOWN, MLAT, DM, FFN}; pg8::StaticOrder S; S.init(g, F.G, (int)blockIdx.x, 1); pg8::EpiStoreRM E{F.DOWN, DM};
+        pg8::gemm_phase<pg8::EpiStoreRM, pg8::StaticOrder, true, true>(glds, g, S, E); }
     SEAM(9);
     if (IN(10)) for (int rep = 0; rep < REP(10); ++rep) ph10_final(F);
 #undef IN
```

After: 1.996 ms, median of 2. -3.0%, faster.
